# Kernel tuning notes

Hardware: AMD Instinct MI355X
Metric: run time of the kernel (lower is better)

The kernel has to match this reference:

```python
"""One inference step of a hybrid decoder layer stack (Hymba-style parallel head groups).

Each layer: x + W_o [ GLA_heads(RMSNorm(x)) ; ConformerConv_groups(RMSNorm(x)) ]  (one combined input
projection whose columns are partitioned between the two mixers, one output projection), then
x + SwiGLU(RMSNorm(x)).  A final RMSNorm ends the trunk.

Inputs:
  x_prompt   (BATCH, SEQ, D_MODEL)         new sequences, positions 0..SEQ-1
  x_sample   (DEC_BATCH, DEC_SEQ, D_MODEL) new tokens at positions PAST_LEN..PAST_LEN+DEC_SEQ-1
  state_gla  (DEPTH, DEC_BATCH, N_HEADS_A, HEAD_K, HEAD_V)  GLA recurrent matrix state
  state_conv (DEPTH, DEC_BATCH, CONV_W-1, D_CONV)           last CONV_W-1 GLU outputs (depthwise conv input)
  weights (leading DEPTH axis except norm_final)
Outputs (tuple):
  y_prompt          (BATCH, SEQ, D_MODEL)
  y_sample          (DEC_BATCH, DEC_SEQ, D_MODEL)
  new_gla_prompt    (DEPTH, BATCH, N_HEADS_A, HEAD_K, HEAD_V)
  new_conv_prompt   (DEPTH, BATCH, CONV_W-1, D_CONV)
  new_gla_sample    (DEPTH, DEC_BATCH, N_HEADS_A, HEAD_K, HEAD_V)
  new_conv_sample   (DEPTH, DEC_BATCH, CONV_W-1, D_CONV)
"""
import jax, jax.numpy as jnp
from jax import lax
import numpy as np

D_MODEL = 2048
BATCH = 4
SEQ = 2048
DEPTH = 1
DEC_BATCH = 128
DEC_SEQ = 1

D_MIX = D_MODEL
D_A = D_MIX // 2
D_CONV = D_MIX - D_A
N_HEADS_A = 4
HEAD_V = D_A // N_HEADS_A
D_K = D_A // 2
HEAD_K = D_K // N_HEADS_A
GATE_RANK = 16
GATE_NORM = 16.0
CHUNK = 16
CONV_W = 31
D_FF = ((8 * D_MODEL // 3 + 255) // 256) * 256
IN_SIZES = (D_K, D_K, D_A, GATE_RANK, D_A, 2 * D_CONV)
IN_COLS = sum(IN_SIZES)
IN_SPLITS = tuple(int(s) for s in np.cumsum(IN_SIZES)[:-1])
RMS_EPS = 1e-6
LN_EPS = 1e-5


def rmsnorm(x, g):
    xf = x.astype(jnp.float32)
    y = xf * lax.rsqrt(jnp.mean(xf * xf, axis=-1, keepdims=True) + RMS_EPS)
    return (y * g.astype(jnp.float32)).astype(x.dtype)


def layernorm(x, g, b):
    xf = x.astype(jnp.float32)
    mu = jnp.mean(xf, axis=-1, keepdims=True)
    xc = xf - mu
    y = xc * lax.rsqrt(jnp.mean(xc * xc, axis=-1, keepdims=True) + LN_EPS)
    return (y * g.astype(jnp.float32) + b.astype(jnp.float32)).astype(x.dtype)


def gla_recurrence(q, k, v, log_a, s0):
    """Per-token gated linear attention S_t = diag(a_t) S_{t-1} + k_t^T v_t, o_t = q_t S_t,
    evaluated in chunks of CHUNK tokens (exact per-token causality inside each chunk).
    q,k,log_a: (B,T,H,DK); v: (B,T,H,DV); s0: (B,H,DK,DV). Returns o (B,T,H,DV) f32, S (B,H,DK,DV) f32."""
    B, T, H, DK = q.shape
    DV = v.shape[-1]
    n = -(-T // CHUNK)
    pad = n * CHUNK - T
    padf = lambda a: jnp.pad(a.astype(jnp.float32), ((0, 0), (0, pad), (0, 0), (0, 0)))
    to_chunks = lambda a: padf(a).reshape(B, n, CHUNK, H, a.shape[-1]).transpose(1, 0, 3, 2, 4)
    qc, kc, vc, gc = to_chunks(q), to_chunks(k), to_chunks(v), to_chunks(log_a)
    causal = jnp.tril(jnp.ones((CHUNK, CHUNK), dtype=bool))[:, :, None]

    def step(S, inp):
        qi, ki, vi, gi = inp
        b = jnp.cumsum(gi, axis=-2)
        diff = b[..., :, None, :] - b[..., None, :, :]
        decay = jnp.exp(jnp.where(causal, diff, -jnp.inf))
        A = jnp.einsum('bhid,bhjd,bhijd->bhij', qi, ki, decay)
        o = jnp.einsum('bhij,bhjv->bhiv', A, vi) + jnp.einsum('bhid,bhdv->bhiv', qi * jnp.exp(b), S)
        b_last = b[..., -1:, :]
        S = jnp.exp(b_last[..., 0, :])[..., None] * S + jnp.einsum(
            'bhjd,bhjv->bhdv', ki * jnp.exp(b_last - b), vi)
        return S, o

    S, o = lax.scan(step, s0.astype(jnp.float32), (qc, kc, vc, gc))
    o = o.transpose(1, 0, 3, 2, 4).reshape(B, n * CHUNK, H, DV)[:, :T]
    return o, S


def causal_depthwise_conv(u, buf, w, b):
    """u: (B,T,C) new rows; buf: (B,CONV_W-1,C) previous rows; w: (CONV_W,C); b: (C,)."""
    full = jnp.concatenate([buf.astype(u.dtype), u], axis=1)
    y = lax.conv_general_dilated(
        full, w.astype(u.dtype)[:, None, :], window_strides=(1,), padding='VALID',
        dimension_numbers=('NWC', 'WIO', 'NWC'), feature_group_count=u.shape[-1])
    return y + b.astype(u.dtype), full[:, -(CONV_W - 1):]


def hybrid_layer(x, s_gla, s_conv, norm_mix, w_in, w_gate_up, b_gate, gla_norm,
                 conv_w, conv_b, conv_ln_g, conv_ln_b, w_out, norm_ffn, w_ffn_in, w_ffn_out):
    B, T, _ = x.shape
    h = rmsnorm(x, norm_mix)
    z = h @ w_in
    q, k, v, g_lr, g_out, u = jnp.split(z, IN_SPLITS, axis=-1)
    q = q.reshape(B, T, N_HEADS_A, HEAD_K) * (HEAD_K ** -0.5)
    k = k.reshape(B, T, N_HEADS_A, HEAD_K)
    v = v.reshape(B, T, N_HEADS_A, HEAD_V)
    gate_logit = (g_lr @ w_gate_up + b_gate).astype(jnp.float32)
    log_a = (jax.nn.log_sigmoid(gate_logit) / GATE_NORM).reshape(B, T, N_HEADS_A, HEAD_K)
    o, S_new = gla_recurrence(q, k, v, log_a, s_gla)
    o = rmsnorm(o, gla_norm) * jax.nn.silu(g_out.reshape(B, T, N_HEADS_A, HEAD_V).astype(jnp.float32))
    o_a = o.reshape(B, T, D_A).astype(x.dtype)
    ua, ug = jnp.split(u, 2, axis=-1)
    glu = ua * jax.nn.sigmoid(ug)
    c, conv_buf_new = causal_depthwise_conv(glu, s_conv, conv_w, conv_b)
    c = jax.nn.silu(layernorm(c, conv_ln_g, conv_ln_b))
    x = x + jnp.concatenate([o_a, c], axis=-1) @ w_out
    hf = rmsnorm(x, norm_ffn) @ w_ffn_in
    f_gate, f_up = jnp.split(hf, 2, axis=-1)
    x = x + (jax.nn.silu(f_gate) * f_up) @ w_ffn_out
    return x, S_new.astype(x.dtype), conv_buf_new.astype(x.dtype)


def setup_inputs(seed: int = 0) -> dict:
    key = jax.random.key(seed)
    ks = jax.random.split(key, 20)
    nrm = lambda k, shape, s: jax.random.normal(k, shape, jnp.float32) * s
    return {
        "x_prompt": nrm(ks[0], (BATCH, SEQ, D_MODEL), 1.0),
        "x_sample": nrm(ks[1], (DEC_BATCH, DEC_SEQ, D_MODEL), 1.0),
        "state_gla": nrm(ks[2], (DEPTH, DEC_BATCH, N_HEADS_A, HEAD_K, HEAD_V), 0.5),
        "state_conv": nrm(ks[3], (DEPTH, DEC_BATCH, CONV_W - 1, D_CONV), 0.5),
        "norm_mix": 1.0 + nrm(ks[4], (DEPTH, D_MODEL), 0.02),
        "w_in": nrm(ks[5], (DEPTH, D_MODEL, IN_COLS), D_MODEL ** -0.5),
        "w_gate_up": nrm(ks[6], (DEPTH, GATE_RANK, D_K), GATE_RANK ** -0.5),
        "b_gate": nrm(ks[7], (DEPTH, D_K), 0.1),
        "gla_norm": 1.0 + nrm(ks[8], (DEPTH, HEAD_V), 0.02),
        "conv_w": nrm(ks[9], (DEPTH, CONV_W, D_CONV), CONV_W ** -0.5),
        "conv_b": nrm(ks[10], (DEPTH, D_CONV), 0.01),
        "conv_ln_g": 1.0 + nrm(ks[11], (DEPTH, D_CONV), 0.02),
        "conv_ln_b": nrm(ks[12], (DEPTH, D_CONV), 0.01),
        "w_out": nrm(ks[13], (DEPTH, D_MIX, D_MODEL), D_MIX ** -0.5),
        "norm_ffn": 1.0 + nrm(ks[14], (DEPTH, D_MODEL), 0.02),
        "w_ffn_in": nrm(ks[15], (DEPTH, D_MODEL, 2 * D_FF), D_MODEL ** -0.5),
        "w_ffn_out": nrm(ks[16], (DEPTH, D_FF, D_MODEL), D_FF ** -0.5),
        "norm_final": 1.0 + nrm(ks[17], (D_MODEL,), 0.02),
    }


def reference(x_prompt, x_sample, state_gla, state_conv, norm_mix, w_in, w_gate_up, b_gate,
              gla_norm, conv_w, conv_b, conv_ln_g, conv_ln_b, w_out, norm_ffn, w_ffn_in,
              w_ffn_out, norm_final):
    yp, ys = x_prompt, x_sample
    bp = x_prompt.shape[0]
    gla_p, conv_p, gla_s, conv_s = [], [], [], []
    for l in range(DEPTH):
        params = (norm_mix[l], w_in[l], w_gate_up[l], b_gate[l], gla_norm[l], conv_w[l], conv_b[l],
                  conv_ln_g[l], conv_ln_b[l], w_out[l], norm_ffn[l], w_ffn_in[l], w_ffn_out[l])
        s0 = jnp.zeros((bp, N_HEADS_A, HEAD_K, HEAD_V), jnp.float32)
        c0 = jnp.zeros((bp, CONV_W - 1, D_CONV), x_prompt.dtype)
        yp, sp, cp = hybrid_layer(yp, s0, c0, *params)
        ys, ss, cs = hybrid_layer(ys, state_gla[l], state_conv[l], *params)
        gla_p.append(sp)
        conv_p.append(cp)
        gla_s.append(ss)
        conv_s.append(cs)
    yp = rmsnorm(yp, norm_final)
    ys = rmsnorm(ys, norm_final)
    return (yp, ys, jnp.stack(gla_p), jnp.stack(conv_p), jnp.stack(gla_s), jnp.stack(conv_s))
```

## Files before the change

### kernel.hip

```cpp
#include <hip/hip_runtime.h>
#include <cstdio>
#include <cstdint>
constexpr int PG8_DUMMY = 0;
namespace pg8 {
#define PG8_LAS __attribute__((address_space(3)))
typedef unsigned short bf16_t;
typedef short bf16x8 __attribute__((ext_vector_type(8)));
typedef float f32x4 __attribute__((ext_vector_type(4)));
typedef unsigned u32x4 __attribute__((ext_vector_type(4)));
constexpr int BM = 256, BK = 64, HALF = 128, HTB = HALF * BK * 2  , STAGE_BYTES = 8 * HTB, NXCD = 8, WGM = 8;

__host__ __device__ __forceinline__ int lds_byte(int r, int c) { const int st = (r >> 4) * 2 + (c >> 5), rr = r & 15, cc = c & 31, ob = rr * 64 + cc * 2; return st * 1024 + (ob ^ (((ob >> 9) & 1) << 5)); }
__host__ __device__ __forceinline__ void stage_rc(int b, int& R, int& C) { const int st = b / 1024, sb = b % 1024, swz = sb ^ (((sb >> 9) & 1) << 5); R = (st >> 1) * 16 + swz / 64; C = (st & 1) * 32 + (swz % 64) / 2; }
__host__ __device__ __forceinline__ int perm32(int rho) { const int n = rho >> 4, i = rho & 15; return 8 * (i >> 2) + 4 * n + (i & 3); }

struct Unit { int pm, pn, k0, nk, mode, slot; };
struct Gemm { const bf16_t* A; const bf16_t* Bt; int M, N, K; };

struct StaticOrder {
    static constexpr bool SK = false;
    int nM, nN, nwg, G, c;
    __host__ __device__ __forceinline__ void init(int M, int N, int G_, int c_) { nM = M / BM; nN = N / BM; nwg = nM * nN; G = G_; c = c_; }
    __host__ __device__ __forceinline__ bool next(int i, Unit& u) const {
        const long L = (long)i * G + c; const bool ok = L < nwg;
        int wgid = ok ? (int)L : 0; { const int q = nwg / NXCD, r = nwg % NXCD, xcd = wgid % NXCD, off = wgid / NXCD; wgid = (xcd < r ? xcd * (q + 1) : r * (q + 1) + (xcd - r) * q) + off; }
        const int nig = WGM * nN, gid = wgid / nig, fm = gid * WGM, gsz = (nM - fm) < WGM ? (nM - fm) : WGM;
        u.pm = fm + ((wgid % nig) % gsz); u.pn = (wgid % nig) / gsz; return ok;
    }
    __device__ __forceinline__ void a_ready(const Unit&) const {}
    __device__ __forceinline__ void done(const Unit&) const {}
};
__device__ __forceinline__ unsigned cvt_pk_bf16(float lo, float hi) { unsigned r; asm volatile("v_cvt_pk_bf16_f32 %0, %1, %2" : "=v"(r) : "v"(lo), "v"(hi)); return r; }
typedef float f32x2 __attribute__((ext_vector_type(2)));
typedef unsigned u32x2v __attribute__((ext_vector_type(2)));
__device__ __forceinline__ float silu_f(float x) { return x * __builtin_amdgcn_rcpf(1.0f + __expf(-x)); }
struct EpiStoreBf16 {
    static constexpr bool PERM = true, AFTER_DRAIN = false;
    bf16_t* O; int ldc;
    __device__ __forceinline__ void operator()(const f32x4 (&acc)[2][2][4][2], const Unit& u, int wr, int wc, int fr, int fq) const {
        const int row0 = u.pm * BM + wr * 64 + fr, col0 = u.pn * BM + wc * 32 + 8 * fq;
#pragma unroll
        for (int ai = 0; ai < 2; ++ai)
#pragma unroll
            for (int m = 0; m < 4; ++m) { bf16_t* rowp = O + (size_t)(row0 + ai * HALF + m * 16) * ldc + col0;
#pragma unroll
                for (int bj = 0; bj < 2; ++bj) { const f32x4 v0 = acc[ai][bj][m][0], v1 = acc[ai][bj][m][1];
                    u32x4 w; w.x = cvt_pk_bf16(v0[0], v0[1]); w.y = cvt_pk_bf16(v0[2], v0[3]); w.z = cvt_pk_bf16(v1[0], v1[1]); w.w = cvt_pk_bf16(v1[2], v1[3]);
                    *(u32x4*)(rowp + bj * HALF) = w; } }
    }
};
struct EpiSwiglu {
    static constexpr bool PERM = true, AFTER_DRAIN = false;
    bf16_t* O; int ldc;
    __device__ __forceinline__ void operator()(const f32x4 (&acc)[2][2][4][2], const Unit& u, int wr, int wc, int fr, int fq) const {
        const int row0 = u.pm * BM + wr * 64 + fr, col0 = u.pn * HALF + wc * 32 + 8 * fq;
#pragma unroll
        for (int ai = 0; ai < 2; ++ai)
#pragma unroll
            for (int m = 0; m < 4; ++m) { bf16_t* rowp = O + (size_t)(row0 + ai * HALF + m * 16) * ldc + col0;
                float h[8];
#pragma unroll
                for (int n = 0; n < 2; ++n)
#pragma unroll
                    for (int e = 0; e < 4; ++e) h[4 * n + e] = silu_f(acc[ai][0][m][n][e]) * acc[ai][1][m][n][e];
                u32x4 w; w.x = cvt_pk_bf16(h[0], h[1]); w.y = cvt_pk_bf16(h[2], h[3]); w.z = cvt_pk_bf16(h[4], h[5]); w.w = cvt_pk_bf16(h[6], h[7]);
                *(u32x4*)rowp = w; }
    }
};
struct EpiResF32 {
    static constexpr bool PERM = false, AFTER_DRAIN = false;
    const float* base0; const float* base1; float* out; int ldc, msplit, mreal; float* part;
    __device__ __forceinline__ void operator()(const f32x4 (&acc)[2][2][4][2], const Unit& u, int wr, int wc, int fr, int fq) const {
        const int row0 = u.pm * BM + wr * 64 + fr, col0 = u.pn * BM + wc * 32 + 4 * fq;
#pragma unroll
        for (int ai = 0; ai < 2; ++ai)
#pragma unroll
            for (int m = 0; m < 4; ++m) { const int row = row0 + ai * HALF + m * 16;
                if (row < mreal) {
                    const float* bp = (row < msplit ? base0 + (size_t)row * ldc : base1 + (size_t)(row - msplit) * ldc) + col0; float* op = out + (size_t)row * ldc + col0;
                    f32x4 b[2][2];
#pragma unroll
                    for (int bj = 0; bj < 2; ++bj)
#pragma unroll
                        for (int n = 0; n < 2; ++n) b[bj][n] = *(const f32x4*)(bp + bj * HALF + n * 16);
#pragma unroll
                    for (int bj = 0; bj < 2; ++bj)
#pragma unroll
                        for (int n = 0; n < 2; ++n) *(f32x4*)(op + bj * HALF + n * 16) = b[bj][n] + acc[ai][bj][m][n];
                } }
    }
    __device__ __forceinline__ void partial(const f32x4 (&acc)[2][2][4][2], const Unit& u, int wr, int wc, int fr, int fq) const {
        float* pp = part + ((size_t)u.slot * HALF + wr * 64 + fr) * ldc + u.pn * BM + wc * 32 + 4 * fq;
#pragma unroll
        for (int m = 0; m < 4; ++m)
#pragma unroll
            for (int bj = 0; bj < 2; ++bj)
#pragma unroll
                for (int n = 0; n < 2; ++n) *(f32x4*)(pp + (size_t)(m * 16) * ldc + bj * HALF + n * 16) = acc[0][bj][m][n];
    }
};
struct TailSplitOrder : StaticOrder {
    static constexpr bool SK = true;
    int nkp, npieces, ntfull;
    __device__ __forceinline__ void init_ts(int Mfull, int N, int K, int G_, int c_, int nkp_) { init(Mfull, N, G_, c_); ntfull = K / BK; nkp = nkp_; npieces = nN * (ntfull / nkp_); }
    __device__ __forceinline__ bool next(int i, Unit& u) const {
        Unit t; t.pm = 0; t.pn = 0;
        const bool full = StaticOrder::next(i, t);
        const long p = (long)i * G + c - nwg; const bool piece = !full && p >= 0 && p < npieces;
        const int pp = piece ? (int)p : 0, ks = pp / nN;
        u.pm = full ? t.pm : nM; u.pn = full ? t.pn : pp - ks * nN; u.slot = full ? 0 : ks; u.k0 = full ? 0 : ks * nkp; u.nk = full ? ntfull : nkp; u.mode = full ? 0 : 3;
        return full || piece;
    }
};
#ifndef SKT_PUB
#define SKT_PUB 1
#endif
#ifndef SKT_COMB
#define SKT_COMB 1
#endif
template <class Epi, class Sched, bool ALIGN_EPI = false, bool SP2 = false>
__device__ __forceinline__ void gemm_phase(PG8_LAS unsigned char* lds, const Gemm g, const Sched& S, const Epi& E) {
    const int tid = threadIdx.x, wid = __builtin_amdgcn_readfirstlane(tid >> 6), lane = tid & 63, wr = wid >> 2, wc = wid & 3, fr = lane & 15, fq = lane >> 4;
    const int K = g.K, nt = K / BK;
    unsigned voffA[2], voffB[2];
#pragma unroll
    for (int i = 0; i < 2; ++i) { int R, C; stage_rc(tid * 16 + i * 8192, R, C); const int Rb = Epi::PERM ? ((R & ~31) + perm32(R & 31)) : R;
        voffA[i] = (unsigned)(R * K + C) * 2u; voffB[i] = (unsigned)(Rb * K + C) * 2u; }
    const size_t kstep = (size_t)(BK * 2);
    const size_t hstep = (size_t)HALF * K * 2;
    const size_t tstep = 2 * hstep;
    const unsigned ldsw = (unsigned)wid * 1024u;
    const int aoff = lds_byte(wr * 64 + fr, fq * 8), boff = lds_byte(wc * 32 + fr, fq * 8);
#define PG8_SA(b, h) (((b) * 2 + (h)) * HTB)
#define PG8_SB(b, h) ((4 + (b) * 2 + (h)) * HTB)
#define PG8_STAGE(bufoff, gbase, voff) do { _Pragma("unroll") for (int _i = 0; _i < 2; ++_i) \
        __builtin_amdgcn_global_load_lds((const unsigned*)((const char*)(gbase) + (voff)[_i]), (PG8_LAS unsigned*)(lds + (bufoff) + ldsw + _i * 8192), 16, 0, 0); } while (0)
#define PG8_LDA(dst, b, h) do { _Pragma("unroll") for (int m = 0; m < 4; ++m) _Pragma("unroll") for (int k = 0; k < 2; ++k) dst[m][k] = *(const PG8_LAS bf16x8*)(lds + PG8_SA(b, h) + aoff + m * 2048 + k * 1024); } while (0)
#define PG8_LDB(dst, b, h) do { _Pragma("unroll") for (int n = 0; n < 2; ++n) _Pragma("unroll") for (int k = 0; k < 2; ++k) dst[n][k] = *(const PG8_LAS bf16x8*)(lds + PG8_SB(b, h) + boff + n * 2048 + k * 1024); } while (0)
#define PG8_MMA(ai, bj, At, Bt) do { __builtin_amdgcn_s_setprio(1); _Pragma("unroll") for (int m = 0; m < 4; ++m) _Pragma("unroll") for (int n = 0; n < 2; ++n) _Pragma("unroll") for (int k = 0; k < 2; ++k) \
        acc[ai][bj][m][n] = __builtin_amdgcn_mfma_f32_16x16x32_bf16(Bt[n][k], At[m][k], acc[ai][bj][m][n], 0, 0, 0); __builtin_amdgcn_s_setprio(0); } while (0)
#define PG8_WAIT_V(n) asm volatile("s_waitcnt vmcnt(" #n ")" ::: "memory")
#define PG8_WAIT_L(n) asm volatile("s_waitcnt lgkmcnt(" #n ")" ::: "memory")
#define PG8_BAR __builtin_amdgcn_s_barrier()
#define PG8_SCHED __builtin_amdgcn_sched_barrier(0)
    Unit cur, nxt; int ui = 0;
    if (!S.next(0, cur)) return;
    if constexpr (!Sched::SK) { cur.k0 = 0; cur.nk = nt; cur.mode = 0; cur.slot = 0; }
    f32x4 acc[2][2][4][2];
#pragma unroll
    for (int a = 0; a < 2; ++a)
#pragma unroll
        for (int b = 0; b < 2; ++b)
#pragma unroll
            for (int m = 0; m < 4; ++m)
#pragma unroll
                for (int n = 0; n < 2; ++n) acc[a][b][m][n] = (f32x4){0.f, 0.f, 0.f, 0.f};
    bf16x8 At[4][2], B0[2][2], B1[2][2];
    const char* cA = (const char*)g.A + (size_t)cur.pm * tstep + (size_t)cur.k0 * kstep; const char* cB = (const char*)g.Bt + (size_t)cur.pn * tstep + (size_t)cur.k0 * kstep;
    S.a_ready(cur);
    if constexpr (SP2) {
        PG8_STAGE(PG8_SB(0, 0), cB, voffB); PG8_STAGE(PG8_SB(0, 1), cB + hstep, voffB); PG8_STAGE(PG8_SA(0, 0), cA, voffA); PG8_STAGE(PG8_SA(0, 1), cA + hstep, voffA);
        if (wr == 1) PG8_BAR;
        PG8_WAIT_V(2); PG8_BAR;
        PG8_STAGE(PG8_SB(1, 0), cB + kstep, voffB); PG8_STAGE(PG8_SA(1, 0), cA + kstep, voffA); PG8_STAGE(PG8_SB(1, 1), cB + hstep + kstep, voffB);
        PG8_WAIT_V(6); PG8_BAR;
    } else {
        PG8_STAGE(PG8_SB(0, 0), cB, voffB); PG8_STAGE(PG8_SA(0, 0), cA, voffA); PG8_STAGE(PG8_SB(0, 1), cB + hstep, voffB); PG8_STAGE(PG8_SA(0, 1), cA + hstep, voffA);
        if (wr == 1) PG8_BAR;
        PG8_WAIT_V(4); PG8_BAR;
        PG8_STAGE(PG8_SB(1, 0), cB + kstep, voffB); PG8_STAGE(PG8_SA(1, 0), cA + kstep, voffA); PG8_STAGE(PG8_SB(1, 1), cB + hstep + kstep, voffB);
        PG8_WAIT_V(6); PG8_BAR;
    }
    for (;;) {
        const bool has_next = S.next(ui + 1, nxt);
        if constexpr (!Sched::SK) { nxt.k0 = 0; nxt.nk = nt; nxt.mode = 0; nxt.slot = 0; }
        const int ntc = cur.nk;
        const char* nA = has_next ? (const char*)g.A + (size_t)nxt.pm * tstep + (size_t)nxt.k0 * kstep : cA; const char* nB = has_next ? (const char*)g.Bt + (size_t)nxt.pn * tstep + (size_t)nxt.k0 * kstep : cB;
        for (int t = 0; t < ntc; t += 2) {
            const bool last = (t == ntc - 2);
            const char* a1 = cA + (size_t)(t + 1) * kstep;
            const char* a2 = last ? nA : cA + (size_t)(t + 2) * kstep; const char* b2 = last ? nB : cB + (size_t)(t + 2) * kstep;
            const char* a3 = a2 + kstep; const char* b3 = b2 + kstep;
            if (last && has_next) S.a_ready(nxt);
            if constexpr (SP2) {
            PG8_LDB(B0, 0, 0); PG8_LDB(B1, 0, 1); PG8_SCHED; PG8_LDA(At, 0, 0); PG8_STAGE(PG8_SA(1, 1), a1 + hstep, voffA);
            PG8_WAIT_V(8); PG8_WAIT_L(0); PG8_BAR; PG8_MMA(0, 0, At, B0); PG8_MMA(0, 1, At, B1); PG8_BAR; PG8_SCHED;
            PG8_LDA(At, 0, 1); PG8_STAGE(PG8_SB(0, 0), b2, voffB); PG8_STAGE(PG8_SB(0, 1), b2 + hstep, voffB); PG8_STAGE(PG8_SA(0, 0), a2, voffA);
            PG8_WAIT_V(8); PG8_WAIT_L(0); PG8_BAR; PG8_MMA(1, 0, At, B0); PG8_MMA(1, 1, At, B1); PG8_BAR; PG8_SCHED;
            PG8_LDB(B0, 1, 0); PG8_LDB(B1, 1, 1); PG8_SCHED; PG8_LDA(At, 1, 0); PG8_STAGE(PG8_SA(0, 1), a2 + hstep, voffA);
            PG8_WAIT_V(8); PG8_WAIT_L(0); PG8_BAR; PG8_MMA(0, 0, At, B0); PG8_MMA(0, 1, At, B1); PG8_BAR; PG8_SCHED;
            PG8_LDA(At, 1, 1); PG8_STAGE(PG8_SB(1, 0), b3, voffB); PG8_STAGE(PG8_SB(1, 1), b3 + hstep, voffB); PG8_STAGE(PG8_SA(1, 0), a3, voffA);
            PG8_WAIT_V(8); PG8_WAIT_L(0); PG8_BAR; PG8_MMA(1, 0, At, B0); PG8_MMA(1, 1, At, B1); PG8_BAR; PG8_SCHED;
            } else {
            PG8_LDB(B0, 0, 0); PG8_SCHED; PG8_LDA(At, 0, 0); PG8_STAGE(PG8_SA(1, 1), a1 + hstep, voffA);
            PG8_WAIT_L(8); PG8_BAR; PG8_WAIT_L(0); PG8_MMA(0, 0, At, B0); PG8_BAR; PG8_SCHED;
            PG8_LDB(B1, 0, 1); PG8_STAGE(PG8_SB(0, 0), b2, voffB);
            PG8_BAR; PG8_WAIT_L(0); PG8_MMA(0, 1, At, B1); PG8_BAR;
            PG8_LDA(At, 0, 1); PG8_STAGE(PG8_SA(0, 0), a2, voffA);
            PG8_BAR; PG8_WAIT_L(0); PG8_MMA(1, 0, At, B0); PG8_BAR; PG8_SCHED;
            PG8_STAGE(PG8_SB(0, 1), b2 + hstep, voffB);
            PG8_WAIT_V(6); PG8_BAR; PG8_MMA(1, 1, At, B1); PG8_BAR;
            PG8_LDB(B0, 1, 0); PG8_SCHED; PG8_LDA(At, 1, 0); PG8_STAGE(PG8_SA(0, 1), a2 + hstep, voffA);
            PG8_WAIT_L(8); PG8_BAR; PG8_WAIT_L(0); PG8_MMA(0, 0, At, B0); PG8_BAR; PG8_SCHED;
            PG8_LDB(B1, 1, 1); PG8_STAGE(PG8_SB(1, 0), b3, voffB);
            PG8_BAR; PG8_WAIT_L(0); PG8_MMA(0, 1, At, B1); PG8_BAR;
            PG8_LDA(At, 1, 1); PG8_STAGE(PG8_SA(1, 0), a3, voffA);
            PG8_BAR; PG8_WAIT_L(0); PG8_MMA(1, 0, At, B0); PG8_BAR; PG8_SCHED;
            PG8_STAGE(PG8_SB(1, 1), b3 + hstep, voffB);
            PG8_WAIT_V(6); PG8_BAR; PG8_MMA(1, 1, At, B1); PG8_BAR;
            }
        }
        if constexpr (ALIGN_EPI) { if (wr == 0) PG8_BAR; }
        if constexpr (!Epi::AFTER_DRAIN) {
            if constexpr (Sched::SK) { if (cur.mode == 3) E.partial(acc, cur, wr, wc, fr, fq); else E(acc, cur, wr, wc, fr, fq); }
            else E(acc, cur, wr, wc, fr, fq);
            S.done(cur); }
        if (!has_next) break;
#pragma unroll
        for (int a = 0; a < 2; ++a)
#pragma unroll
            for (int b = 0; b < 2; ++b)
#pragma unroll
                for (int m = 0; m < 4; ++m)
#pragma unroll
                    for (int n = 0; n < 2; ++n) acc[a][b][m][n] = (f32x4){0.f, 0.f, 0.f, 0.f};
        cur = nxt; cA = nA; cB = nB; ++ui;
        if constexpr (ALIGN_EPI) { if (wr == 1) PG8_BAR; }
    }
    PG8_WAIT_V(0);
    if constexpr (!ALIGN_EPI) { if (wr == 0) PG8_BAR; }
    PG8_BAR;
    if constexpr (Epi::AFTER_DRAIN) { E.fused(acc, cur, wr, wc, fr, fq, lds, wid, lane); S.done(cur); }
#undef PG8_SA
#undef PG8_SB
#undef PG8_STAGE
#undef PG8_LDA
#undef PG8_LDB
#undef PG8_MMA
#undef PG8_WAIT_V
#undef PG8_WAIT_L
#undef PG8_BAR
#undef PG8_SCHED
}
}

constexpr int NWAVES = 8;
constexpr int DM = 2048, MP = 8192, MS = 128, MR = MP + MS  , MPAD = 8448  , SEQ = 2048, NB = 4;
constexpr int NH = 4, HK = 128, HV = 256, DK = 512, DA = 1024, DC_ = 1024, GR = 16, CW = 31, DFF = 5632;
constexpr int N1 = 5136, N1P = 5376;
constexpr int ZQ = 0, ZK = 512, ZV = 1024, ZGO = 2048, ZUA = 3072, ZUG = 4096, ZGL = 5120;
constexpr int CH = 64, NCH = SEQ / CH;
constexpr float RMS_EPS = 1e-6f, LN_EPS = 1e-5f;
constexpr size_t O_YP = 0, O_YS = (size_t)MP * DM, O_GP = O_YS + (size_t)MS * DM, O_CP = O_GP + (size_t)NB * NH * HK * HV, O_GS = O_CP + (size_t)NB * 30 * DC_,
                 O_CS = O_GS + (size_t)MS * NH * HK * HV, O_END = O_CS + (size_t)MS * 30 * DC_;
constexpr size_t MiB = 1u << 20;
constexpr size_t WS_CTL = 0, CTL_ZERO_BYTES = 1 * MiB;
constexpr size_t WS_W1 = 2 * MiB;
constexpr size_t WS_W2 = 23 * MiB;
constexpr size_t WS_W3 = 31 * MiB;
constexpr size_t WS_W4 = 75 * MiB;
constexpr size_t WS_H = 97 * MiB;
constexpr size_t WS_QT = WS_H, WS_KH = WS_H + 8 * MiB, WS_VT = WS_H + 16 * MiB;
constexpr size_t WS_Z = 130 * MiB;
constexpr size_t WS_MIX = 217 * MiB;
constexpr size_t WS_HID = 130 * MiB;
constexpr size_t WS_END = 250 * MiB;
static_assert(WS_Z + (size_t)MPAD * N1P * 2 <= WS_MIX && WS_HID + (size_t)MPAD * DFF * 2 <= WS_END && WS_W1 + (size_t)N1P * DM * 2 <= WS_W2 && WS_W3 + (size_t)2 * DFF * DM * 2 <= WS_W4 && WS_W4 + (size_t)DM * DFF * 2 <= WS_H, "d_ws map");
constexpr size_t DO_O32 = 0, DO_AM = 32 * MiB, DO_DC = 36 * MiB;
constexpr int CW_TMO = 0, CW_BAR = 4096, CW_SK2 = 16384, CW_SK4 = 16384 + 264 * 64;
constexpr size_t WS_SK2 = WS_Z, WS_SK4 = WS_W1;
static_assert((size_t)32 * 128 * DM * 4 <= WS_MIX - WS_Z && WS_SK4 + (size_t)44 * 128 * DM * 4 <= WS_W4, "K-split slabs");
constexpr int RING_OFF = 0, RING_BYTES = 131072;
constexpr int LDSCTL_OFF = RING_BYTES, MISC_OFF = LDSCTL_OFF + 320;
constexpr int LDS_BYTES = 147456;

#define GAS __attribute__((address_space(1)))
#define LAS __attribute__((address_space(3)))
typedef unsigned short bf16;
typedef unsigned v4u __attribute__((ext_vector_type(4)));
typedef unsigned v2u __attribute__((ext_vector_type(2)));
typedef float f32x4 __attribute__((ext_vector_type(4)));
typedef float f32x2 __attribute__((ext_vector_type(2)));
typedef short bf16x8 __attribute__((ext_vector_type(8)));
typedef GAS unsigned gu32;
typedef GAS unsigned long long gu64;
#define RLX_AGENT __ATOMIC_RELAXED, __HIP_MEMORY_SCOPE_AGENT
#define LDS_WAIT() asm volatile("s_waitcnt lgkmcnt(0)" ::: "memory")
#define VM_WAIT() asm volatile("s_waitcnt vmcnt(0)" ::: "memory")
__device__ __forceinline__ unsigned f2bf(float f) { unsigned u = __builtin_bit_cast(unsigned, f); return (u + 0x7fffu + ((u >> 16) & 1u)) >> 16; }
__device__ __forceinline__ unsigned pk2(float lo, float hi) { return f2bf(lo) | (f2bf(hi) << 16); }
__device__ __forceinline__ float bf2f(unsigned short b) { return __builtin_bit_cast(float, (unsigned)b << 16); }
__device__ __forceinline__ float bflo(unsigned w) { return __builtin_bit_cast(float, w << 16); }
__device__ __forceinline__ float bfhi(unsigned w) { return __builtin_bit_cast(float, w & 0xffff0000u); }
__device__ __forceinline__ float sigmoid_f(float x) { return __builtin_amdgcn_rcpf(1.0f + __expf(-x)); }
__device__ __forceinline__ float silu_f(float x) { return x * sigmoid_f(x); }
__device__ __forceinline__ float logsigmoid_f(float x) { return fminf(x, 0.f) - log1pf(__expf(-fabsf(x))); }
#define XB_TMO      128
#define XB_XCNT(j)  (256  + 64 * (j))
#define XB_XSUB(j)  (1280 + 64 * (j))
#define XB_XGEN(j)  (2304 + 64 * (j))
#define XB_TOP      3328
#define XB_TOPGEN   3392
#define XCD_BAR_WORDS 3456
#define XB_SPIN_CAP (1u << 18)

__device__ __forceinline__ unsigned xb_ld(unsigned* p)              { return __hip_atomic_load(p, __ATOMIC_RELAXED, __HIP_MEMORY_SCOPE_AGENT); }
__device__ __forceinline__ unsigned xb_add(unsigned* p, unsigned v) { return __hip_atomic_fetch_add(p, v, __ATOMIC_RELAXED, __HIP_MEMORY_SCOPE_AGENT); }
__device__ __forceinline__ unsigned xb_xcc_id() { return (unsigned)__builtin_amdgcn_s_getreg((3 << 11) | 20) & 0xFu; }
#define XB_SPIN(cond, bar) do { unsigned _sp = 0; while (cond) { __builtin_amdgcn_s_sleep(1); \
    if ((++_sp & 255u) == 0u) { if (xb_ld(&(bar)[XB_TMO])) break; if (_sp > XB_SPIN_CAP) { atomicAdd(&(bar)[XB_TMO], 1u); break; } } } } while (0)

struct XcdBarrier {
    unsigned* bar; unsigned x;
    volatile LAS unsigned* st;
};

__device__ __forceinline__ XcdBarrier xcd_barrier_post(unsigned* bar, volatile LAS unsigned* st) {
    XcdBarrier b; b.bar = bar; b.x = xb_xcc_id(); b.st = st;
    if (threadIdx.x == 0) (void)xb_add(&bar[XB_XCNT(b.x)], 1u);
    return b;
}
__device__ __forceinline__ void xcd_barrier_complete(unsigned* bar, unsigned x, unsigned& nloc, unsigned& nx) {
    const unsigned G = gridDim.x * gridDim.y * gridDim.z;
    unsigned sum, cnt, mine, sp = 0u;
    for (;;) {
        sum = 0u; cnt = 0u; mine = 0u;
#pragma unroll
        for (unsigned j = 0; j < 16; ++j) { const unsigned c = xb_ld(&bar[XB_XCNT(j)]); sum += c; cnt += (c > 0u) ? 1u : 0u; mine = (j == x) ? c : mine; }
        if (sum == G) break;
        __builtin_amdgcn_s_sleep(1);
        if ((++sp & 255u) == 0u) { if (xb_ld(&bar[XB_TMO])) break; if (sp > XB_SPIN_CAP) { atomicAdd(&bar[XB_TMO], 1u); break; } }
    }
    nloc = mine > 0u ? mine : 1u; nx = cnt > 0u ? cnt : 1u;
}

__device__ __forceinline__ void xcd_barrier(const XcdBarrier& b) {
    asm volatile("s_waitcnt vmcnt(0)" ::: "memory");
    __syncthreads();
    if (threadIdx.x == 0) {
        unsigned* bar = b.bar;
        __builtin_amdgcn_s_waitcnt(0);
        unsigned nloc = b.st[0], nx = b.st[1];
        if (nloc == 0u) { xcd_barrier_complete(bar, b.x, nloc, nx); b.st[0] = nloc; b.st[1] = nx; }
        const unsigned old = xb_add(&bar[XB_XSUB(b.x)], 1u);
        const unsigned gen = old / nloc;
        if (old + 1u == (gen + 1u) * nloc) {
            __builtin_amdgcn_fence(__ATOMIC_RELEASE, "agent");
            asm volatile("s_waitcnt vmcnt(0)" ::: "memory");
            const unsigned og = xb_add(&bar[XB_TOP], 1u);
            const unsigned tg = og / nx;
            if (og + 1u == (tg + 1u) * nx) xb_add(&bar[XB_TOPGEN], 1u);
            else XB_SPIN(xb_ld(&bar[XB_TOPGEN]) == tg, bar);
            __builtin_amdgcn_fence(__ATOMIC_ACQUIRE, "agent");
            xb_add(&bar[XB_XGEN(b.x)], 1u);
            asm volatile("s_waitcnt vmcnt(0)" ::: "memory");
        } else {
            XB_SPIN(xb_ld(&bar[XB_XGEN(b.x)]) == gen, bar);
            __builtin_amdgcn_fence(__ATOMIC_ACQUIRE, "agent");
            asm volatile("s_waitcnt vmcnt(0)" ::: "memory");
        }
    }
    __syncthreads();
}
struct Args { const float* in[18]; float* out; unsigned char* ws; int ph_lo, ph_hi; };
#define P_xp (A.in[0])
#define P_xs (A.in[1])
#define P_sgla (A.in[2])
#define P_sconv (A.in[3])
#define P_norm_mix (A.in[4])
#define P_w_in (A.in[5])
#define P_wgu (A.in[6])
#define P_bgate (A.in[7])
#define P_gla_norm (A.in[8])
#define P_conv_w (A.in[9])
#define P_conv_b (A.in[10])
#define P_ln_g (A.in[11])
#define P_ln_b (A.in[12])
#define P_w_out (A.in[13])
#define P_norm_ffn (A.in[14])
#define P_w_ffn_in (A.in[15])
#define P_w_ffn_out (A.in[16])
#define P_norm_final (A.in[17])
#define P_W1t ((bf16*)(A.ws + WS_W1))
#define P_W2t ((bf16*)(A.ws + WS_W2))
#define P_W3t ((bf16*)(A.ws + WS_W3))
#define P_W4t ((bf16*)(A.ws + WS_W4))
#define P_H ((bf16*)(A.ws + WS_H))
#define P_Z ((bf16*)(A.ws + WS_Z))
#define P_MIX ((bf16*)(A.ws + WS_MIX))
#define P_HID ((bf16*)(A.ws + WS_HID))
#define P_QT ((bf16*)(A.ws + WS_QT))
#define P_KH ((bf16*)(A.ws + WS_KH))
#define P_VT ((bf16*)(A.ws + WS_VT))
#define P_out (A.out)
#define P_O32 ((float*)((unsigned char*)A.out + DO_O32))
#define P_AM ((bf16*)((unsigned char*)A.out + DO_AM))
#define P_DCb ((float*)((unsigned char*)A.out + DO_DC))

struct Frame {
    LAS unsigned char* lds;
    volatile LAS unsigned* MISC;
    gu32* ctl;
    int tid, lane, wave, vcu, G;
};
__device__ __forceinline__ float wave_sum(float v) {
#pragma unroll
    for (int o = 1; o < 64; o <<= 1) v += __shfl_xor(v, o);
    return v;
}
__device__ __forceinline__ float dot4(f32x4 a, f32x4 b) { return (a.x * b.x + a.y * b.y) + (a.z * b.z + a.w * b.w); }

template <int MAP> __device__ __forceinline__ int srccol(int n) {
    if (MAP == 1) return n < 2048 ? n : (n < 5120 ? n + 16 : (n < 5136 ? n - 3072 : -1));
    if (MAP == 3) { const int t = n >> 8, r = n & 255; return r < 128 ? 128 * t + r : DFF + 128 * t + (r - 128); }
    return n;
}
template <int MAP> __device__ __forceinline__ void p0_transpose_item(const float* W, int K, int Nsrc, int Ndst, bf16* WT, LAS float* scr, int item, int lane) {
    const int nblk = Ndst / 32, kb = item / nblk, nb = item % nblk, k0 = 64 * kb, n0 = 32 * nb;
    const int sc = srccol<MAP>(n0 + (lane & 31));
    const float* src = W + (size_t)k0 * Nsrc + (sc >= 0 ? sc : 0);
#pragma unroll 8
    for (int i = 0; i < 32; ++i) { const int kk = 2 * i + (lane >> 5); const float v = src[(size_t)kk * Nsrc]; scr[kk * 33 + (lane & 31)] = sc >= 0 ? v : 0.f; }
    LDS_WAIT(); asm volatile("" ::: "memory");
    const int c = lane & 7;
#pragma unroll
    for (int j = 0; j < 4; ++j) { const int n = (lane >> 3) + 8 * j; const LAS float* s = scr + (8 * c) * 33 + n;
        v4u o; o.x = pk2(s[0 * 33], s[1 * 33]); o.y = pk2(s[2 * 33], s[3 * 33]); o.z = pk2(s[4 * 33], s[5 * 33]); o.w = pk2(s[6 * 33], s[7 * 33]);
        *(GAS v4u*)(WT + (size_t)(n0 + n) * K + k0 + 8 * c) = o; }
    LDS_WAIT(); asm volatile("" ::: "memory");
}
__device__ __forceinline__ void rms_row_to_bf16(const float* xrow, const float* gain, bf16* orow, int lane, const float* part = nullptr, int ns = 0, size_t pstride = 0, float* xout = nullptr) {
    const GAS f32x4* xr = (const GAS f32x4*)xrow + lane; const GAS f32x4* gr = (const GAS f32x4*)gain + lane;
    f32x4 v[8]; float s = 0.f;
#pragma unroll
    for (int j = 0; j < 8; ++j) v[j] = xr[64 * j];
    for (int k = 0; k < ns; k += 2) {
        const GAS f32x4* pr0 = (const GAS f32x4*)(part + (size_t)k * pstride) + lane; const GAS f32x4* pr1 = (const GAS f32x4*)(part + (size_t)(k + 1) * pstride) + lane;
        f32x4 t0[8], t1[8];
#pragma unroll
        for (int j = 0; j < 8; ++j) { t0[j] = pr0[64 * j]; t1[j] = pr1[64 * j]; }
#pragma unroll
        for (int j = 0; j < 8; ++j) v[j] += t0[j] + t1[j]; }
    if (xout) { GAS f32x4* xo = (GAS f32x4*)xout + lane;
#pragma unroll
        for (int j = 0; j < 8; ++j) xo[64 * j] = v[j]; }
#pragma unroll
    for (int j = 0; j < 8; ++j) s += dot4(v[j], v[j]);
    const float rstd = 1.0f / sqrtf(wave_sum(s) * (1.f / DM) + RMS_EPS);
    GAS v2u* o8 = (GAS v2u*)orow + lane;
#pragma unroll
    for (int j = 0; j < 8; ++j) { const f32x4 g = gr[64 * j]; v2u o; o.x = pk2(v[j].x * rstd * g.x, v[j].y * rstd * g.y); o.y = pk2(v[j].z * rstd * g.z, v[j].w * rstd * g.w); o8[64 * j] = o; }
}
__device__ __forceinline__ void rms_row_inplace(float* xrow, const float* gain, int lane, const float* part = nullptr, int ns = 0, size_t pstride = 0) {
    GAS f32x4* xr = (GAS f32x4*)xrow + lane; const GAS f32x4* gr = (const GAS f32x4*)gain + lane;
    f32x4 v[8]; float s = 0.f;
#pragma unroll
    for (int j = 0; j < 8; ++j) v[j] = xr[64 * j];
    for (int k = 0; k < ns; k += 2) {
        const GAS f32x4* pr0 = (const GAS f32x4*)(part + (size_t)k * pstride) + lane; const GAS f32x4* pr1 = (const GAS f32x4*)(part + (size_t)(k + 1) * pstride) + lane;
        f32x4 t0[8], t1[8];
#pragma unroll
        for (int j = 0; j < 8; ++j) { t0[j] = pr0[64 * j]; t1[j] = pr1[64 * j]; }
#pragma unroll
        for (int j = 0; j < 8; ++j) v[j] += t0[j] + t1[j]; }
#pragma unroll
    for (int j = 0; j < 8; ++j) s += dot4(v[j], v[j]);
    const float rstd = 1.0f / sqrtf(wave_sum(s) * (1.f / DM) + RMS_EPS);
#pragma unroll
    for (int j = 0; j < 8; ++j) { const f32x4 g = gr[64 * j]; xr[64 * j] = v[j] * rstd * g; }
}
template <int NS> __device__ __forceinline__ void sample_row_unit(const float* base, const float* part, size_t pstride, const float* gain, float* xout, bf16* obf, float* of32, LAS float* red, int wave, int lane) {
    const int col = 256 * wave + 4 * lane;
    f32x4 v = *(const GAS f32x4*)(base + col);
    f32x4 t[NS];
#pragma unroll
    for (int k = 0; k < NS; ++k) t[k] = *(const GAS f32x4*)(part + (size_t)k * pstride + col);
#pragma unroll
    for (int k = 0; k < NS; ++k) v += t[k];
    if (xout) *(GAS f32x4*)(xout + col) = v;
    const float s = wave_sum(dot4(v, v));
    if (lane == 0) red[wave] = s;
    __syncthreads();
    float tot = 0.f;
#pragma unroll
    for (int w = 0; w < 8; ++w) tot += red[w];
    const float rstd = 1.0f / sqrtf(tot * (1.f / DM) + RMS_EPS);
    const f32x4 g = *(const GAS f32x4*)(gain + col); const f32x4 r = v * rstd * g;
    if (obf) { v2u o; o.x = pk2(r.x, r.y); o.y = pk2(r.z, r.w); *(GAS v2u*)(obf + col) = o; }
    if (of32) *(GAS f32x4*)(of32 + col) = r;
    __syncthreads();
}
__device__ __forceinline__ void p0_prologue(Frame& F, const Args& A) {
    LAS float* scr = (LAS float*)(F.lds + RING_OFF + F.wave * 16384);
    const int gw = F.vcu * NWAVES + F.wave, NGW = F.G * NWAVES;
    constexpr int I_1 = (DM / 64) * (N1P / 32), I_2 = (DM / 64) * (DM / 32), I_3 = (DM / 64) * (2 * DFF / 32), I_4 = (DFF / 64) * (DM / 32);
    constexpr int NITEMS = I_1 + I_2 + I_3 + I_4;
    for (int it = gw; it < NITEMS; it += NGW) {
        int r = it;
        if (r < I_1) { p0_transpose_item<1>(P_w_in, DM, N1, N1P, P_W1t, scr, r, F.lane); continue; } r -= I_1;
        if (r < I_2) { p0_transpose_item<0>(P_w_out, DM, DM, DM, P_W2t, scr, r, F.lane); continue; } r -= I_2;
        if (r < I_3) { p0_transpose_item<3>(P_w_ffn_in, DM, 2 * DFF, 2 * DFF, P_W3t, scr, r, F.lane); continue; } r -= I_3;
        p0_transpose_item<0>(P_w_ffn_out, DFF, DM, DM, P_W4t, scr, r, F.lane);
    }
    for (int m = gw; m < MPAD; m += NGW) {
        if (m < MR) rms_row_to_bf16(m < MP ? P_xp + (size_t)m * DM : P_xs + (size_t)(m - MP) * DM, P_norm_mix, P_H + (size_t)m * DM, F.lane);
        else { GAS v4u* o = (GAS v4u*)(P_H + (size_t)m * DM) + F.lane;
#pragma unroll
            for (int j = 0; j < 4; ++j) o[64 * j] = (v4u){0u, 0u, 0u, 0u}; }
    }
}

__device__ __forceinline__ void gla_prep_unit(Frame& F, const Args& A, int bh, int c) {
    const int tid = F.tid, b = bh >> 2, h = bh & 3, row0 = b * SEQ + c * CH;
    LAS float* GL = (LAS float*)(F.lds + RING_OFF);
    LAS float* BL = (LAS float*)(F.lds + RING_OFF + 4608);
    LAS bf16* QS = (LAS bf16*)(F.lds + RING_OFF + 8192);
    LAS bf16* KS = (LAS bf16*)(F.lds + RING_OFF + 25600);
    LAS bf16* VR = (LAS bf16*)(F.lds + RING_OFF + 43008);
    const size_t uc = (size_t)bh * NCH + c;
    const bf16* Zc = P_Z + (size_t)row0 * N1P;
    {
        v4u pq[2], pk[2], pv[4];
#pragma unroll
        for (int k = 0; k < 2; ++k) { const int p = tid + 512 * k, i = p >> 4, ch = p & 15;
            pq[k] = *(const GAS v4u*)(Zc + (size_t)i * N1P + ZQ + h * HK + 8 * ch); pk[k] = *(const GAS v4u*)(Zc + (size_t)i * N1P + ZK + h * HK + 8 * ch); }
#pragma unroll
        for (int k = 0; k < 4; ++k) { const int p = tid + 512 * k, i = p >> 5, ch = p & 31; pv[k] = *(const GAS v4u*)(Zc + (size_t)i * N1P + ZV + h * HV + 8 * ch); }
        v4u pg = (v4u){0u, 0u, 0u, 0u};
        if (tid < 128) pg = *(const GAS v4u*)(Zc + (size_t)(tid >> 1) * N1P + ZGL + 8 * (tid & 1));
#pragma unroll
        for (int k = 0; k < 2; ++k) { const int p = tid + 512 * k, i = p >> 4, ch = p & 15; *(LAS v4u*)(QS + i * 136 + 8 * ch) = pq[k]; *(LAS v4u*)(KS + i * 136 + 8 * ch) = pk[k]; }
#pragma unroll
        for (int k = 0; k < 4; ++k) { const int p = tid + 512 * k, i = p >> 5, ch = p & 31; *(LAS v4u*)(VR + i * 264 + 8 * ch) = pv[k]; }
        if (tid < 128) { LAS float* gp = GL + (tid >> 1) * 17 + 8 * (tid & 1);
            gp[0] = bflo(pg.x); gp[1] = bfhi(pg.x); gp[2] = bflo(pg.y); gp[3] = bfhi(pg.y); gp[4] = bflo(pg.z); gp[5] = bfhi(pg.z); gp[6] = bflo(pg.w); gp[7] = bfhi(pg.w); }
    }
    const int d = tid & 127, g = tid >> 7;
    float wg[16];
#pragma unroll
    for (int r = 0; r < 16; ++r) wg[r] = P_wgu[r * DK + h * HK + d];
    const float bg = P_bgate[h * HK + d];
    __syncthreads();
    float bcum[16]; float run = 0.f;
#pragma unroll
    for (int ii = 0; ii < 16; ++ii) { const int i = g * 16 + ii; float x = bg;
#pragma unroll
        for (int r = 0; r < 16; ++r) x += GL[i * 17 + r] * wg[r];
        run += logsigmoid_f(x) * (1.0f / 16.0f); bcum[ii] = run; }
    BL[g * 128 + d] = run;
    __syncthreads();
    float off = 0.f, tot = 0.f;
#pragma unroll
    for (int gg = 0; gg < 4; ++gg) { const float t = BL[gg * 128 + d]; off += (gg < g) ? t : 0.f; tot += t; }
    const float scale = 0.08838834764831845f;
    unsigned khw[8];
#pragma unroll
    for (int ii = 0; ii < 16; ++ii) { const int i = g * 16 + ii; const float bb = bcum[ii] + off;
        const float q = bf2f(QS[i * 136 + d]) * scale * __expf(bb);
        const float kv = bf2f(KS[i * 136 + d]);
        const unsigned qb = f2bf(q), ktb = f2bf(kv * __expf(-bb)), khb = f2bf(kv * __expf(tot - bb));
        QS[i * 136 + d] = (bf16)qb; KS[i * 136 + d] = (bf16)ktb;
        if (ii & 1) khw[ii >> 1] |= khb << 16; else khw[ii >> 1] = khb; }
    { GAS v4u* kp = (GAS v4u*)(P_KH + (uc * 128 + d) * 64 + g * 16);
      kp[0] = (v4u){khw[0], khw[1], khw[2], khw[3]}; kp[1] = (v4u){khw[4], khw[5], khw[6], khw[7]}; }
    if (g == 0) P_DCb[uc * 128 + d] = __expf(tot);
    { const int n = tid & 255, jh = tid >> 8; unsigned vw[16];
#pragma unroll
      for (int jj = 0; jj < 32; ++jj) { const unsigned v = VR[(32 * jh + jj) * 264 + n];
          if (jj & 1) vw[jj >> 1] |= v << 16; else vw[jj >> 1] = v; }
      GAS v4u* vp = (GAS v4u*)(P_VT + (uc * 256 + n) * 64 + 32 * jh);
#pragma unroll
      for (int k = 0; k < 4; ++k) vp[k] = (v4u){vw[4 * k], vw[4 * k + 1], vw[4 * k + 2], vw[4 * k + 3]}; }
    __syncthreads();
    {
#pragma unroll
        for (int k = 0; k < 2; ++k) { const int p = tid + 512 * k, i = p >> 4, s = (p >> 2) & 3, fq = p & 3;
            const v2u lo = *(const LAS v2u*)(QS + i * 136 + 32 * s + 4 * fq), hi = *(const LAS v2u*)(QS + i * 136 + 32 * s + 16 + 4 * fq);
            *(GAS v4u*)(P_QT + (uc * 64 + i) * 128 + 32 * s + 8 * fq) = (v4u){lo.x, lo.y, hi.x, hi.y}; }
    }
    { const int fr = F.lane & 15, fq = F.lane >> 4;
#pragma unroll
      for (int tt = 0; tt < 2; ++tt) { const int id = 2 * F.wave + tt, it = id >> 2, jt = id & 3;
          f32x4 acc = (f32x4){0.f, 0.f, 0.f, 0.f};
          if (jt <= it) {
#pragma unroll
              for (int s = 0; s < 4; ++s) { const bf16x8 a = *(const LAS bf16x8*)(KS + (jt * 16 + fr) * 136 + 32 * s + 8 * fq); const bf16x8 bq = *(const LAS bf16x8*)(QS + (it * 16 + fr) * 136 + 32 * s + 8 * fq);
                  acc = __builtin_amdgcn_mfma_f32_16x16x32_bf16(a, bq, acc, 0, 0, 0); } }
          const int i = it * 16 + fr, j0 = jt * 16 + 4 * fq;
#pragma unroll
          for (int r = 0; r < 4; ++r) if (j0 + r > i) acc[r] = 0.f;
          v2u o; o.x = pk2(acc[0], acc[1]); o.y = pk2(acc[2], acc[3]);
          *(GAS v2u*)(P_AM + (uc * 64 + i) * 64 + j0) = o; } }
    __syncthreads();
}
__device__ __forceinline__ void ln_silu_row(const LAS float* cs, const float* lng, const float* lnb, bf16* orow, int lane) {
    f32x4 x[4]; float s = 0.f;
#pragma unroll
    for (int j = 0; j < 4; ++j) { x[j] = *(const LAS f32x4*)(cs + 256 * j + 4 * lane); s += (x[j].x + x[j].y) + (x[j].z + x[j].w); }
    const float mean = wave_sum(s) * (1.f / DC_); float q = 0.f;
#pragma unroll
    for (int j = 0; j < 4; ++j) { x[j] = x[j] - mean; q += dot4(x[j], x[j]); }
    const float rstd = 1.0f / sqrtf(wave_sum(q) * (1.f / DC_) + LN_EPS);
#pragma unroll
    for (int j = 0; j < 4; ++j) { const f32x4 g = *(const GAS f32x4*)(lng + 256 * j + 4 * lane), bb = *(const GAS f32x4*)(lnb + 256 * j + 4 * lane);
        const f32x4 y = x[j] * rstd * g + bb; v2u o; o.x = pk2(silu_f(y.x), silu_f(y.y)); o.y = pk2(silu_f(y.z), silu_f(y.w));
        *(GAS v2u*)(orow + 256 * j + 4 * lane) = o; }
}
__device__ __forceinline__ void conv_prompt_unit(Frame& F, const Args& A, int b, int tb) {
    LAS float* CS = (LAS float*)(F.lds + RING_OFF);
    const int t0 = tb * 16, c = 2 * F.tid;
    f32x2 wt[31];
#pragma unroll
    for (int w = 0; w < 31; ++w) wt[w] = *(const GAS f32x2*)(P_conv_w + w * DC_ + c);
    const f32x2 bias = *(const GAS f32x2*)(P_conv_b + c);
    f32x2 acc[16];
#pragma unroll
    for (int tt = 0; tt < 16; ++tt) acc[tt] = bias;
#pragma unroll
    for (int r = 0; r < 46; ++r) { const int t = t0 - 30 + r, tc = t < 0 ? 0 : t; const bf16* zr = P_Z + (size_t)(b * SEQ + tc) * N1P;
        const unsigned ua = *(const GAS unsigned*)(zr + ZUA + c), ug = *(const GAS unsigned*)(zr + ZUG + c);
        const float m = t >= 0 ? 1.f : 0.f;
        f32x2 g; g.x = m * bflo(ua) * sigmoid_f(bflo(ug)); g.y = m * bfhi(ua) * sigmoid_f(bfhi(ug));
#pragma unroll
        for (int tt = 0; tt < 16; ++tt) { if (r - tt >= 0 && r - tt < 31) acc[tt] += g * wt[(r - tt >= 0 && r - tt < 31) ? r - tt : 0]; }
        if ((r & 3) == 3) { asm volatile("" ::: "memory"); __builtin_amdgcn_sched_barrier(0); }
    }
#pragma unroll
    for (int tt = 0; tt < 16; ++tt) *(LAS f32x2*)(CS + tt * 1024 + c) = acc[tt];
    __syncthreads();
#pragma unroll
    for (int k = 0; k < 2; ++k) { const int tt = 2 * F.wave + k; ln_silu_row(CS + tt * 1024, P_ln_g, P_ln_b, P_MIX + (size_t)(b * SEQ + t0 + tt) * DM + DA, F.lane); }
    __syncthreads();
}
__device__ __forceinline__ void conv_state_prompt_row(Frame& F, const Args& A, int b, int rr) {
    const bf16* zr = P_Z + (size_t)(b * SEQ + SEQ - 30 + rr) * N1P; float* orow = P_out + O_CP + ((size_t)b * 30 + rr) * DC_;
#pragma unroll
    for (int j = 0; j < 4; ++j) { const int c = 256 * j + 4 * F.lane; const v2u ua = *(const GAS v2u*)(zr + ZUA + c), ug = *(const GAS v2u*)(zr + ZUG + c);
        f32x4 g; g.x = bflo(ua.x) * sigmoid_f(bflo(ug.x)); g.y = bfhi(ua.x) * sigmoid_f(bfhi(ug.x)); g.z = bflo(ua.y) * sigmoid_f(bflo(ug.y)); g.w = bfhi(ua.y) * sigmoid_f(bfhi(ug.y));
        *(GAS f32x4*)(orow + c) = g; }
}
__device__ __forceinline__ void conv_sample_unit(Frame& F, const Args& A, int b) {
    LAS float* CS = (LAS float*)(F.lds + RING_OFF);
    const bf16* zr = P_Z + (size_t)(MP + b) * N1P;
    const int c = 2 * F.tid;
    f32x2 acc = *(const GAS f32x2*)(P_conv_b + c);
    f32x2 hv[30];
#pragma unroll
    for (int w = 0; w < 30; ++w) hv[w] = *(const GAS f32x2*)(P_sconv + ((size_t)b * 30 + w) * DC_ + c);
    const unsigned ua = *(const GAS unsigned*)(zr + ZUA + c), ug = *(const GAS unsigned*)(zr + ZUG + c);
#pragma unroll
    for (int w = 0; w < 30; ++w) { acc += hv[w] * *(const GAS f32x2*)(P_conv_w + w * DC_ + c); if (w >= 1) *(GAS f32x2*)(P_out + O_CS + ((size_t)b * 30 + (w - 1)) * DC_ + c) = hv[w]; }
    f32x2 gl; gl.x = bflo(ua) * sigmoid_f(bflo(ug)); gl.y = bfhi(ua) * sigmoid_f(bfhi(ug));
    acc += gl * *(const GAS f32x2*)(P_conv_w + 30 * DC_ + c);
    *(GAS f32x2*)(P_out + O_CS + ((size_t)b * 30 + 29) * DC_ + c) = gl;
    *(LAS f32x2*)(CS + c) = acc;
    __syncthreads();
    if (F.wave == 0) ln_silu_row(CS, P_ln_g, P_ln_b, P_MIX + (size_t)(MP + b) * DM + DA, F.lane);
    __syncthreads();
}
__device__ __forceinline__ void gla_sample_item(Frame& F, const Args& A, int item) {
    const int b = item >> 2, h = item & 3, tid = F.tid;
    LAS float* AD = (LAS float*)(F.lds + RING_OFF);
    LAS float* KD = AD + 128; LAS float* QD = AD + 256; LAS float* VD = AD + 384;
    LAS float* OP = AD + 640;
    const bf16* zr = P_Z + (size_t)(MP + b) * N1P;
    const int n4 = 4 * F.lane;
    const float* Sin = P_sgla + (size_t)(b * NH + h) * HK * HV; float* Sout = P_out + O_GS + (size_t)(b * NH + h) * HK * HV;
    f32x4 s[16];
#pragma unroll
    for (int dd = 0; dd < 16; ++dd) s[dd] = *(const GAS f32x4*)(Sin + (size_t)(16 * F.wave + dd) * HV + n4);
    if (tid < 128) { const int d = tid; float x = P_bgate[h * HK + d];
#pragma unroll
        for (int r = 0; r < 16; ++r) x += bf2f(zr[ZGL + r]) * P_wgu[r * DK + h * HK + d];
        AD[d] = __expf(logsigmoid_f(x) * (1.0f / 16.0f)); KD[d] = bf2f(zr[ZK + h * HK + d]); QD[d] = bf2f(zr[ZQ + h * HK + d]) * 0.08838834764831845f; }
    else if (tid < 384) { const int n = tid - 128; VD[n] = bf2f(zr[ZV + h * HV + n]); }
    __syncthreads();
    const f32x4 v4 = *(const LAS f32x4*)(VD + n4);
    f32x4 oacc = (f32x4){0.f, 0.f, 0.f, 0.f};
#pragma unroll
    for (int dd = 0; dd < 16; ++dd) { const int d = 16 * F.wave + dd;
        const f32x4 sn = s[dd] * AD[d] + v4 * KD[d]; *(GAS f32x4*)(Sout + (size_t)d * HV + n4) = sn; oacc += sn * QD[d]; }
    *(LAS f32x4*)(OP + F.wave * 256 + n4) = oacc;
    __syncthreads();
    if (F.wave == 0) { f32x4 o4 = (f32x4){0.f, 0.f, 0.f, 0.f};
#pragma unroll
        for (int w = 0; w < 8; ++w) o4 += *(const LAS f32x4*)(OP + w * 256 + n4);
        const float rstd = 1.0f / sqrtf(wave_sum(dot4(o4, o4)) * (1.f / HV) + RMS_EPS);
        const f32x4 gn = *(const GAS f32x4*)(P_gla_norm + n4); const v2u go = *(const GAS v2u*)(zr + ZGO + h * HV + n4);
        v2u o; o.x = pk2(o4.x * rstd * gn.x * silu_f(bflo(go.x)), o4.y * rstd * gn.y * silu_f(bfhi(go.x))); o.y = pk2(o4.z * rstd * gn.z * silu_f(bflo(go.y)), o4.w * rstd * gn.w * silu_f(bfhi(go.y)));
        *(GAS v2u*)(P_MIX + (size_t)(MP + b) * DM + h * HV + n4) = o; }
    __syncthreads();
}
constexpr int SQ_AM = 0, SQ_QT = 9216, SQ_KH = 26624, SQ_VT = 45056, SQ_DC = 49664, SQ_BUF = 50176, SQ_NP = 2848, SQ_LT = 384;
__device__ __forceinline__ void seq_issue(v4u (&R)[8], const bf16* AMc, const bf16* QTc, const bf16* KHc, const bf16* VTc, const float* DCc, int lt) {
#pragma unroll
    for (int k = 0; k < 8; ++k) { const int P = lt + SQ_LT * k; const bf16* src = AMc;
        if (P < 512) src = AMc + (P >> 3) * 64 + (P & 7) * 8;
        else if (P < 1536) { const int q = P - 512; src = QTc + (q >> 4) * 128 + (q & 15) * 8; }
        else if (P < 2560) { const int q = P - 1536; src = KHc + (q >> 3) * 64 + (q & 7) * 8; }
        else if (P < 2816) { const int q = P - 2560; src = VTc + (q >> 3) * 64 + (q & 7) * 8; }
        else if (P < SQ_NP) { const int q = P - 2816; src = (const bf16*)DCc + q * 8; }
        R[k] = *(const GAS v4u*)src; }
}
__device__ __forceinline__ void seq_stash(const v4u (&R)[8], LAS unsigned char* buf, int lt) {
#pragma unroll
    for (int k = 0; k < 8; ++k) { const int P = lt + SQ_LT * k; int dst = 0;
        if (P < 512) dst = SQ_AM + (P >> 3) * 144 + (P & 7) * 16;
        else if (P < 1536) { const int q = P - 512; dst = SQ_QT + (q >> 4) * 272 + (q & 15) * 16; }
        else if (P < 2560) { const int q = P - 1536; dst = SQ_KH + (q >> 3) * 144 + (q & 7) * 16; }
        else if (P < 2816) { const int q = P - 2560; dst = SQ_VT + (q >> 3) * 144 + (q & 7) * 16; }
        else { const int q = P - 2816; dst = SQ_DC + q * 16; }
        if (P < SQ_NP) *(LAS v4u*)(buf + dst) = R[k]; }
}
__device__ __forceinline__ void gla_seq_wg(Frame& F, const Args& A, int item) {
    const int bh = item >> 3, grp = item & 7, b = bh >> 2, h = bh & 3, fr = F.lane & 15, fq = F.lane >> 4;
    LAS unsigned char* lds0 = F.lds + RING_OFF;
    const bool loader = F.wave >= 2; const int lt = F.tid - 128;
    const size_t uc0 = (size_t)bh * NCH;
    const bf16* AM0 = P_AM + uc0 * 64 * 64; const bf16* QT0 = P_QT + uc0 * 64 * 128; const bf16* KH0 = P_KH + uc0 * 128 * 64; const bf16* VT0 = P_VT + uc0 * 256 * 64 + (size_t)(grp * 32) * 64; const float* DC0 = P_DCb + uc0 * 128;
    v4u RA[8], RB[8];
    f32x4 S[8];
#pragma unroll
    for (int dt = 0; dt < 8; ++dt) S[dt] = (f32x4){0.f, 0.f, 0.f, 0.f};
#define SEQ_ISSUE(R, CC) do { const size_t o_ = (size_t)(CC); seq_issue(R, AM0 + o_ * 64 * 64, QT0 + o_ * 64 * 128, KH0 + o_ * 128 * 64, VT0 + o_ * 256 * 64, DC0 + o_ * 128, lt); } while (0)
    if (loader) { SEQ_ISSUE(RA, 0); SEQ_ISSUE(RB, 1); seq_stash(RA, lds0, lt); SEQ_ISSUE(RA, 2); }
    __syncthreads();
    const int n0 = grp * 32 + 16 * F.wave;
#define SEQ_COMPUTE(CC) do { \
            const LAS unsigned char* buf = lds0 + ((CC) & 1) * SQ_BUF; \
            bf16x8 vt[2]; \
_Pragma("unroll") \
            for (int ks = 0; ks < 2; ++ks) vt[ks] = *(const LAS bf16x8*)(buf + SQ_VT + (16 * F.wave + fr) * 144 + (32 * ks + 8 * fq) * 2); \
            f32x4 o[4]; \
_Pragma("unroll") \
            for (int m = 0; m < 4; ++m) { o[m] = (f32x4){0.f, 0.f, 0.f, 0.f}; \
_Pragma("unroll") \
                for (int ks = 0; ks < 2; ++ks) { const bf16x8 a = *(const LAS bf16x8*)(buf + SQ_AM + (16 * m + fr) * 144 + (32 * ks + 8 * fq) * 2); o[m] = __builtin_amdgcn_mfma_f32_16x16x32_bf16(vt[ks], a, o[m], 0, 0, 0); } } \
            bf16x8 sb[4]; \
_Pragma("unroll") \
            for (int s = 0; s < 4; ++s) { v4u w; w.x = pk2(S[2 * s][0], S[2 * s][1]); w.y = pk2(S[2 * s][2], S[2 * s][3]); w.z = pk2(S[2 * s + 1][0], S[2 * s + 1][1]); w.w = pk2(S[2 * s + 1][2], S[2 * s + 1][3]); sb[s] = __builtin_bit_cast(bf16x8, w); } \
_Pragma("unroll") \
            for (int m = 0; m < 4; ++m) \
_Pragma("unroll") \
                for (int s = 0; s < 4; ++s) { const bf16x8 a = *(const LAS bf16x8*)(buf + SQ_QT + (16 * m + fr) * 272 + (32 * s + 8 * fq) * 2); o[m] = __builtin_amdgcn_mfma_f32_16x16x32_bf16(sb[s], a, o[m], 0, 0, 0); } \
_Pragma("unroll") \
            for (int m = 0; m < 4; ++m) *(GAS f32x4*)(P_O32 + (size_t)(b * SEQ + (CC) * CH + 16 * m + fr) * DA + h * HV + n0 + 4 * fq) = o[m]; \
_Pragma("unroll") \
            for (int dt = 0; dt < 8; ++dt) { const f32x4 dc = *(const LAS f32x4*)(buf + SQ_DC + (16 * dt + 4 * fq) * 4); S[dt] = S[dt] * dc; \
_Pragma("unroll") \
                for (int ks = 0; ks < 2; ++ks) { const bf16x8 a = *(const LAS bf16x8*)(buf + SQ_KH + (16 * dt + fr) * 144 + (32 * ks + 8 * fq) * 2); S[dt] = __builtin_amdgcn_mfma_f32_16x16x32_bf16(a, vt[ks], S[dt], 0, 0, 0); } } \
        } while (0)
#pragma unroll 1
    for (int c = 0; c < NCH; c += 2) {
        if (loader) { seq_stash(RB, lds0 + SQ_BUF, lt); if (c + 3 < NCH) SEQ_ISSUE(RB, c + 3); }
        else SEQ_COMPUTE(c);
        __syncthreads();
        if (loader) { if (c + 2 < NCH) seq_stash(RA, lds0, lt); if (c + 4 < NCH) SEQ_ISSUE(RA, c + 4); }
        else SEQ_COMPUTE(c + 1);
        __syncthreads();
    }
#undef SEQ_COMPUTE
#undef SEQ_ISSUE
    if (!loader) {
#pragma unroll
        for (int dt = 0; dt < 8; ++dt)
#pragma unroll
            for (int r = 0; r < 4; ++r) P_out[O_GP + ((size_t)bh * HK + 16 * dt + 4 * fq + r) * HV + n0 + fr] = S[dt][r];
    }
}
__device__ __forceinline__ void gla_onorm_item(Frame& F, const Args& A, int row, int h) {
    const int n4 = 4 * F.lane;
    const f32x4 o4 = *(const GAS f32x4*)(P_O32 + (size_t)row * DA + h * HV + n4);
    const float rstd = 1.0f / sqrtf(wave_sum(dot4(o4, o4)) * (1.f / HV) + RMS_EPS);
    const f32x4 gn = *(const GAS f32x4*)(P_gla_norm + n4); const v2u go = *(const GAS v2u*)(P_Z + (size_t)row * N1P + ZGO + h * HV + n4);
    v2u o; o.x = pk2(o4.x * rstd * gn.x * silu_f(bflo(go.x)), o4.y * rstd * gn.y * silu_f(bfhi(go.x))); o.y = pk2(o4.z * rstd * gn.z * silu_f(bflo(go.y)), o4.w * rstd * gn.w * silu_f(bfhi(go.y)));
    *(GAS v2u*)(P_MIX + (size_t)row * DM + h * HV + n4) = o;
}
constexpr int NKP2 = 2, NKP4 = 4;

#ifdef EXTRA_PHASE
#define MK_N_LAUNCHES 10
#endif
#ifndef MK_N_LAUNCHES
#define MK_N_LAUNCHES 1
#endif
constexpr int N_PHASES = 10;
constexpr int N_LAUNCHES = MK_N_LAUNCHES;
__global__ void __launch_bounds__(NWAVES * 64, 2) hymba_fwd(Args args) {
    extern __shared__ __attribute__((aligned(16))) unsigned char lds[];
    Frame F;
    F.lds = (LAS unsigned char*)lds;
    F.MISC = (volatile LAS unsigned*)(F.lds + MISC_OFF);
    F.tid = threadIdx.x; F.lane = F.tid & 63; F.wave = __builtin_amdgcn_readfirstlane(F.tid >> 6);
    F.G = gridDim.x; { const int bx = blockIdx.x; F.vcu = (F.G % 8 == 0) ? (bx % 8) * (F.G / 8) + bx / 8 : bx; }
    const Args& A = args;
    F.ctl = (gu32*)(args.ws + WS_CTL);
    for (int u = F.tid; u < (LDS_BYTES - LDSCTL_OFF) / 4; u += NWAVES * 64) ((LAS unsigned*)(F.lds + LDSCTL_OFF))[u] = 0u;
    __syncthreads();
    XcdBarrier bar; bar.bar = (unsigned*)(F.ctl + CW_BAR); bar.x = 0; bar.st = nullptr;
    if (N_LAUNCHES == 1) bar = xcd_barrier_post((unsigned*)(F.ctl + CW_BAR), F.MISC + 8);
    const int lo = args.ph_lo, hi = args.ph_hi;
#ifndef REP_MASK
#define REP_MASK 0
#endif
#define REPS(k) (((REP_MASK >> (k)) & 1) ? 2 : 1)
#ifndef P2A_REP
#define P2A_REP 0
#endif
#ifndef P2A_MASK
#define P2A_MASK 15
#endif
#ifndef PH_MASK
#define PH_MASK 0x3ff
#endif
#define IN(k) (((PH_MASK >> (k)) & 1) && lo <= (k) && (k) < hi)
#define SEAM(k) do { if (IN(k) && IN((k) + 1)) xcd_barrier(bar); } while (0)
    const int gw = F.vcu * NWAVES + F.wave, NGW = F.G * NWAVES;

    if (IN(0)) for (int rep_ = 0; rep_ < REPS(0); ++rep_) { p0_prologue(F, A); }
    SEAM(0);
    if (IN(1)) for (int rep_ = 0; rep_ < REPS(1); ++rep_) {
        pg8::Gemm g{P_H, P_W1t, MPAD, N1P, DM}; pg8::StaticOrder S; S.init(MPAD, N1P, F.G, (int)blockIdx.x);
        pg8::EpiStoreBf16 E{P_Z, N1P};
        pg8::gemm_phase<pg8::EpiStoreBf16, pg8::StaticOrder, true, true>(F.lds + RING_OFF, g, S, E);
    }
    SEAM(1);
    if (IN(2)) for (int rep_ = 0; rep_ < REPS(2); ++rep_) {
        constexpr int U_PREP = NB * NH * NCH, U_CONVP = NB * (SEQ / 16), U_CONVS = MS;
        for (int q_ = 0; q_ < ((P2A_REP & 2) ? 2 : 1); ++q_) if (P2A_MASK & 2) { for (int r = F.vcu; r < U_PREP; r += F.G) gla_prep_unit(F, A, r / NCH, r % NCH); }
        for (int q_ = 0; q_ < ((P2A_REP & 4) ? 2 : 1); ++q_) if (P2A_MASK & 4) { for (int r = F.vcu; r < U_CONVP; r += F.G) conv_prompt_unit(F, A, r / (SEQ / 16), r % (SEQ / 16)); }
        { const int gw2 = F.vcu * NWAVES + F.wave; for (int r = gw2; r < NB * 30; r += F.G * NWAVES) conv_state_prompt_row(F, A, r / 30, r % 30); }
        for (int q_ = 0; q_ < ((P2A_REP & 8) ? 2 : 1); ++q_) if (P2A_MASK & 8) { for (int r = F.G - 1 - F.vcu; r < U_CONVS; r += F.G) conv_sample_unit(F, A, r); }
    }
    SEAM(2);
    if (IN(3)) for (int rep_ = 0; rep_ < REPS(3); ++rep_) {
        { const int bx = (int)blockIdx.x; if (bx < NB * NH * 8) gla_seq_wg(F, A, (bx & 7) * (NB * NH) + (bx >> 3));
          else { const int nrest = F.G - NB * NH * 8; for (int r = bx - NB * NH * 8; r < MS * NH; r += nrest) gla_sample_item(F, A, r); } }
    }
    SEAM(3);
    if (IN(4)) for (int rep_ = 0; rep_ < REPS(4); ++rep_) { for (int it = gw; it < MP * NH; it += NGW) gla_onorm_item(F, A, it >> 2, it & 3); }
    SEAM(4);
    if (IN(5)) for (int rep_ = 0; rep_ < REPS(5); ++rep_) {
        pg8::Gemm g{P_MIX, P_W2t, MPAD, DM, DM}; pg8::TailSplitOrder S; S.init_ts(MP, DM, DM, F.G, (int)blockIdx.x, NKP2);
        pg8::EpiResF32 E{P_xp, P_xs, P_out, DM, MP, MP, (float*)(A.ws + WS_SK2)};
        pg8::gemm_phase<pg8::EpiResF32, pg8::TailSplitOrder, true, true>(F.lds + RING_OFF, g, S, E);
    }
    SEAM(5);
    if (IN(6)) for (int rep_ = 0; rep_ < REPS(6); ++rep_) {
        for (int r = F.vcu; r < MS; r += F.G)
            sample_row_unit<(DM / 64) / NKP2>(P_xs + (size_t)r * DM, (const float*)(A.ws + WS_SK2) + (size_t)r * DM, (size_t)128 * DM, P_norm_ffn, P_out + (size_t)(MP + r) * DM, P_H + (size_t)(MP + r) * DM, nullptr, (LAS float*)(F.lds + RING_OFF), F.wave, F.lane);
        for (int m = NGW - 1 - gw; m < MP; m += NGW) rms_row_to_bf16(P_out + (size_t)m * DM, P_norm_ffn, P_H + (size_t)m * DM, F.lane); }
    SEAM(6);
    if (IN(7)) for (int rep_ = 0; rep_ < REPS(7); ++rep_) {
        pg8::Gemm g{P_H, P_W3t, MPAD, 2 * DFF, DM}; pg8::StaticOrder S; S.init(MPAD, 2 * DFF, F.G, (int)blockIdx.x);
        pg8::EpiSwiglu E{P_HID, DFF};
        pg8::gemm_phase<pg8::EpiSwiglu, pg8::StaticOrder, true, true>(F.lds + RING_OFF, g, S, E);
    }
    SEAM(7);
    if (IN(8)) for (int rep_ = 0; rep_ < REPS(8); ++rep_) {
        pg8::Gemm g{P_HID, P_W4t, MPAD, DM, DFF}; pg8::TailSplitOrder S; S.init_ts(MP, DM, DFF, F.G, (int)blockIdx.x, NKP4);
        pg8::EpiResF32 E{P_out, P_out, P_out, DM, MP, MP, (float*)(A.ws + WS_SK4)};
        pg8::gemm_phase<pg8::EpiResF32, pg8::TailSplitOrder, true, true>(F.lds + RING_OFF, g, S, E);
    }
    SEAM(8);
    if (IN(9)) for (int rep_ = 0; rep_ < REPS(9); ++rep_) {
        for (int r = F.vcu; r < MS; r += F.G)
            sample_row_unit<(DFF / 64) / NKP4>(P_out + (size_t)(MP + r) * DM, (const float*)(A.ws + WS_SK4) + (size_t)r * DM, (size_t)128 * DM, P_norm_final, nullptr, nullptr, P_out + (size_t)(MP + r) * DM, (LAS float*)(F.lds + RING_OFF), F.wave, F.lane);
        for (int m = NGW - 1 - gw; m < MP; m += NGW) rms_row_inplace(P_out + (size_t)m * DM, P_norm_final, F.lane); }
#undef IN
#undef SEAM
}

extern "C" void kernel_launch(void* const* d_in, const int* in_sizes, int n_in, void* d_out, int out_size, void* d_ws, size_t ws_size, hipStream_t stream) {
    static int grid = 0;
    if (grid == 0) {
        if (n_in != 18 || in_sizes[0] != MP * DM || (size_t)out_size != O_END || ws_size < WS_END) {
            fprintf(stderr, "kernel_launch: shape mismatch: n_in %d in0 %d out %d ws %zu (need %zu); nothing launched\n", n_in, n_in > 0 ? in_sizes[0] : -1, out_size, ws_size, (size_t)WS_END); grid = -1; return; }
        int dev = 0, cus = 0, per_cu = 0;
        if (hipGetDevice(&dev) != hipSuccess || hipDeviceGetAttribute(&cus, hipDeviceAttributeMultiprocessorCount, dev) != hipSuccess) { grid = -1; return; }
        if (hipFuncSetAttribute((const void*)hymba_fwd, hipFuncAttributeMaxDynamicSharedMemorySize, LDS_BYTES) != hipSuccess) { fprintf(stderr, "kernel_launch: hipFuncSetAttribute failed\n"); grid = -1; return; }
        if (hipOccupancyMaxActiveBlocksPerMultiprocessor(&per_cu, (const void*)hymba_fwd, NWAVES * 64, LDS_BYTES) != hipSuccess || per_cu < 1)
            fprintf(stderr, "kernel_launch: note: occupancy query reports %d workgroups per CU\n", per_cu);
        (void)hipGetLastError();
        grid = cus;
    }
    if (grid < 0) return;
    if (N_LAUNCHES == 1) { if (hipMemsetAsync((char*)d_ws + WS_CTL, 0, CTL_ZERO_BYTES, stream) != hipSuccess) return; }
    Args a{};
    for (int i = 0; i < 18; ++i) a.in[i] = (const float*)d_in[i];
    a.out = (float*)d_out; a.ws = (unsigned char*)d_ws;
    for (int li = 0; li < N_LAUNCHES; ++li) {
        a.ph_lo = (N_LAUNCHES == 1) ? 0 : li; a.ph_hi = (N_LAUNCHES == 1) ? N_PHASES : li + 1;
        hipLaunchKernelGGL(hymba_fwd, dim3(grid), dim3(NWAVES * 64), LDS_BYTES, stream, a);
        const hipError_t le = hipPeekAtLastError();
        if (le != hipSuccess) { fprintf(stderr, "kernel_launch: launch %d failed: %s\n", li, hipGetErrorName(le)); break; }
#ifdef EXTRA_PHASE
        if (N_LAUNCHES != 1 && li == EXTRA_PHASE) hipLaunchKernelGGL(hymba_fwd, dim3(grid), dim3(NWAVES * 64), LDS_BYTES, stream, a);
#endif
    }
}
```

Baseline: 1.019 ms.

## Fuse residual RMSNorm into out-proj and FFN-down GEMM epilogues; overlap weight transposes

```diff
diff --git a/kernel.hip b/kernel.hip
--- a/kernel.hip
+++ b/kernel.hip
@@ -35,7 +35,7 @@
 typedef unsigned u32x2v __attribute__((ext_vector_type(2)));
 __device__ __forceinline__ float silu_f(float x) { return x * __builtin_amdgcn_rcpf(1.0f + __expf(-x)); }
 struct EpiStoreBf16 {
-    static constexpr bool PERM = true, AFTER_DRAIN = false;
+    static constexpr bool PERM = true, AFTER_DRAIN = false, HAS_INIT = false;
     bf16_t* O; int ldc;
     __device__ __forceinline__ void operator()(const f32x4 (&acc)[2][2][4][2], const Unit& u, int wr, int wc, int fr, int fq) const {
         const int row0 = u.pm * BM + wr * 64 + fr, col0 = u.pn * BM + wc * 32 + 8 * fq;
@@ -50,7 +50,7 @@
     }
 };
 struct EpiSwiglu {
-    static constexpr bool PERM = true, AFTER_DRAIN = false;
+    static constexpr bool PERM = true, AFTER_DRAIN = false, HAS_INIT = false;
     bf16_t* O; int ldc;
     __device__ __forceinline__ void operator()(const f32x4 (&acc)[2][2][4][2], const Unit& u, int wr, int wc, int fr, int fq) const {
         const int row0 = u.pm * BM + wr * 64 + fr, col0 = u.pn * HALF + wc * 32 + 8 * fq;
@@ -68,8 +68,8 @@
     }
 };
 struct EpiResF32 {
-    static constexpr bool PERM = false, AFTER_DRAIN = false;
-    const float* base0; const float* base1; float* out; int ldc, msplit, mreal; float* part;
+    static constexpr bool PERM = false, AFTER_DRAIN = false, HAS_INIT = false;
+    const float* base0; const float* base1; float* out; int ldc, msplit, mreal; float* part; float sc;
     __device__ __forceinline__ void operator()(const f32x4 (&acc)[2][2][4][2], const Unit& u, int wr, int wc, int fr, int fq) const {
         const int row0 = u.pm * BM + wr * 64 + fr, col0 = u.pn * BM + wc * 32 + 4 * fq;
 #pragma unroll
@@ -86,7 +86,7 @@
 #pragma unroll
                     for (int bj = 0; bj < 2; ++bj)
 #pragma unroll
-                        for (int n = 0; n < 2; ++n) *(f32x4*)(op + bj * HALF + n * 16) = b[bj][n] + acc[ai][bj][m][n];
+                        for (int n = 0; n < 2; ++n) *(f32x4*)(op + bj * HALF + n * 16) = b[bj][n] + acc[ai][bj][m][n] * sc;
                 } }
     }
     __device__ __forceinline__ void partial(const f32x4 (&acc)[2][2][4][2], const Unit& u, int wr, int wc, int fr, int fq) const {
@@ -101,15 +101,141 @@
 };
 struct TailSplitOrder : StaticOrder {
     static constexpr bool SK = true;
-    int nkp, npieces, ntfull;
-    __device__ __forceinline__ void init_ts(int Mfull, int N, int K, int G_, int c_, int nkp_) { init(Mfull, N, G_, c_); ntfull = K / BK; nkp = nkp_; npieces = nN * (ntfull / nkp_); }
+    int nkp, npieces, ntfull; bool pieces_first;
+    __device__ __forceinline__ void init_ts(int Mfull, int N, int K, int G_, int c_, int nkp_, bool pf = false) { init(Mfull, N, G_, c_); ntfull = K / BK; nkp = nkp_; npieces = nN * (ntfull / nkp_); pieces_first = pf; }
     __device__ __forceinline__ bool next(int i, Unit& u) const {
+        const bool mine = pieces_first && c < npieces;
+        const int is = pieces_first ? (mine ? i - 1 : i) : i;
         Unit t; t.pm = 0; t.pn = 0;
-        const bool full = StaticOrder::next(i, t);
-        const long p = (long)i * G + c - nwg; const bool piece = !full && p >= 0 && p < npieces;
+        const bool full = (is >= 0) && StaticOrder::next(is, t);
+        const long p = pieces_first ? (long)c : (long)i * G + c - nwg; const bool piece = !full && (pieces_first ? (mine && i == 0) : (p >= 0 && p < npieces));
         const int pp = piece ? (int)p : 0, ks = pp / nN;
         u.pm = full ? t.pm : nM; u.pn = full ? t.pn : pp - ks * nN; u.slot = full ? 0 : ks; u.k0 = full ? 0 : ks * nkp; u.nk = full ? ntfull : nkp; u.mode = full ? 0 : 3;
         return full || piece;
+    }
+};
+struct RowStats {
+    float* xbuf; unsigned* cnt; float eps;
+    __device__ __forceinline__ void run(const f32x4 (&v)[2][2][4][2], const Unit& u, int wr, int wc, int fr, int fq, PG8_LAS unsigned char* lds, int wid, int lane) const {
+        PG8_LAS float* P = (PG8_LAS float*)lds;
+        PG8_LAS float* S = (PG8_LAS float*)(lds + 4096);
+#pragma unroll
+        for (int ai = 0; ai < 2; ++ai)
+#pragma unroll
+            for (int m = 0; m < 4; ++m) { float s = 0.f;
+#pragma unroll
+                for (int bj = 0; bj < 2; ++bj)
+#pragma unroll
+                    for (int n = 0; n < 2; ++n) { const f32x4 x = v[ai][bj][m][n]; s += (x[0] * x[0] + x[1] * x[1]) + (x[2] * x[2] + x[3] * x[3]); }
+                s += __shfl_xor(s, 16); s += __shfl_xor(s, 32);
+                if (fq == 0) P[(ai * HALF + wr * 64 + m * 16 + fr) * 4 + wc] = s; }
+        asm volatile("s_waitcnt lgkmcnt(0)" ::: "memory"); __builtin_amdgcn_s_barrier(); asm volatile("" ::: "memory");
+        const int row = wid * 32 + (lane & 31);
+        if (lane < 32) { const float t = (P[row * 4 + 0] + P[row * 4 + 1]) + (P[row * 4 + 2] + P[row * 4 + 3]);
+            __hip_atomic_store(xbuf + ((size_t)(u.pm * BM + row) * 8 + u.pn), t, __ATOMIC_RELAXED, __HIP_MEMORY_SCOPE_AGENT); }
+        asm volatile("s_waitcnt vmcnt(0)" ::: "memory");
+        if (lane == 0) __hip_atomic_fetch_add(cnt + 64 * u.pm, 1u, __ATOMIC_RELAXED, __HIP_MEMORY_SCOPE_AGENT);
+        if (wid == 0) { unsigned polls = 0;
+            while ((unsigned)__builtin_amdgcn_readfirstlane(__hip_atomic_load(cnt + 64 * u.pm, __ATOMIC_RELAXED, __HIP_MEMORY_SCOPE_AGENT)) < 64u) { __builtin_amdgcn_s_sleep(2); if (++polls > (1u << 22)) break; }
+            __builtin_amdgcn_fence(__ATOMIC_ACQUIRE, "agent"); }
+        asm volatile("s_waitcnt vmcnt(0) lgkmcnt(0)" ::: "memory"); __builtin_amdgcn_s_barrier(); asm volatile("" ::: "memory");
+        if (lane < 32) { const float* sl = xbuf + (size_t)(u.pm * BM + row) * 8; float tot = 0.f;
+#pragma unroll
+            for (int t = 0; t < 8; ++t) tot += __hip_atomic_load(sl + t, __ATOMIC_RELAXED, __HIP_MEMORY_SCOPE_AGENT);
+            S[row] = 1.0f / sqrtf(tot * (1.0f / 2048.0f) + eps); }
+        asm volatile("s_waitcnt vmcnt(0) lgkmcnt(0)" ::: "memory"); __builtin_amdgcn_s_barrier(); asm volatile("" ::: "memory");
+    }
+};
+struct EpiResNormBf16 {
+    static constexpr bool PERM = false, AFTER_DRAIN = true, HAS_INIT = true;
+    const float* base; float* out; bf16_t* xn; const float* gain; int ldc; float* part; RowStats st;
+    __device__ __forceinline__ void init(f32x4 (&acc)[2][2][4][2], const Unit& u, int wr, int wc, int fr, int fq) const {
+        const bool piece = (u.mode == 3); const int col0 = u.pn * BM + wc * 32 + 4 * fq;
+#pragma unroll
+        for (int ai = 0; ai < 2; ++ai)
+#pragma unroll
+            for (int m = 0; m < 4; ++m) { const size_t off = (size_t)(u.pm * BM + ai * HALF + wr * 64 + m * 16 + fr) * ldc + col0;
+#pragma unroll
+                for (int bj = 0; bj < 2; ++bj)
+#pragma unroll
+                    for (int n = 0; n < 2; ++n) { f32x4 v = (f32x4){0.f, 0.f, 0.f, 0.f}; if (!piece) v = *(const f32x4*)(base + off + bj * HALF + n * 16); acc[ai][bj][m][n] = v; } }
+    }
+    __device__ __forceinline__ void partial(const f32x4 (&acc)[2][2][4][2], const Unit& u, int wr, int wc, int fr, int fq) const {
+        float* pp = part + ((size_t)u.slot * HALF + wr * 64 + fr) * ldc + u.pn * BM + wc * 32 + 4 * fq;
+#pragma unroll
+        for (int m = 0; m < 4; ++m)
+#pragma unroll
+            for (int bj = 0; bj < 2; ++bj)
+#pragma unroll
+                for (int n = 0; n < 2; ++n) *(f32x4*)(pp + (size_t)(m * 16) * ldc + bj * HALF + n * 16) = acc[0][bj][m][n];
+    }
+    __device__ __forceinline__ void fused(f32x4 (&acc)[2][2][4][2], const Unit& u, int wr, int wc, int fr, int fq, PG8_LAS unsigned char* lds, int wid, int lane) const {
+        const PG8_LAS float* S = (const PG8_LAS float*)(lds + 4096);
+        const int col0 = u.pn * BM + wc * 32 + 4 * fq;
+#pragma unroll
+        for (int ai = 0; ai < 2; ++ai)
+#pragma unroll
+            for (int m = 0; m < 4; ++m) { const size_t off = (size_t)(u.pm * BM + ai * HALF + wr * 64 + m * 16 + fr) * ldc + col0;
+#pragma unroll
+                for (int bj = 0; bj < 2; ++bj)
+#pragma unroll
+                    for (int n = 0; n < 2; ++n) *(f32x4*)(out + off + bj * HALF + n * 16) = acc[ai][bj][m][n]; }
+        st.run(acc, u, wr, wc, fr, fq, lds, wid, lane);
+        f32x4 gv[2][2];
+#pragma unroll
+        for (int bj = 0; bj < 2; ++bj)
+#pragma unroll
+            for (int n = 0; n < 2; ++n) gv[bj][n] = *(const f32x4*)(gain + col0 + bj * HALF + n * 16);
+#pragma unroll
+        for (int ai = 0; ai < 2; ++ai)
+#pragma unroll
+            for (int m = 0; m < 4; ++m) { const int r = ai * HALF + wr * 64 + m * 16 + fr; const float rs = S[r]; const size_t off = (size_t)(u.pm * BM + r) * ldc + col0;
+#pragma unroll
+                for (int bj = 0; bj < 2; ++bj)
+#pragma unroll
+                    for (int n = 0; n < 2; ++n) { const f32x4 o = acc[ai][bj][m][n] * rs * gv[bj][n]; u32x2v w; w.x = cvt_pk_bf16(o[0], o[1]); w.y = cvt_pk_bf16(o[2], o[3]); *(u32x2v*)(xn + off + bj * HALF + n * 16) = w; } }
+    }
+};
+struct EpiResNormF32 {
+    static constexpr bool PERM = false, AFTER_DRAIN = true, HAS_INIT = true;
+    float* out; const float* gain; int ldc; float* part; RowStats st;
+    __device__ __forceinline__ void init(f32x4 (&acc)[2][2][4][2], const Unit& u, int wr, int wc, int fr, int fq) const {
+        const bool piece = (u.mode == 3); const int col0 = u.pn * BM + wc * 32 + 4 * fq;
+#pragma unroll
+        for (int ai = 0; ai < 2; ++ai)
+#pragma unroll
+            for (int m = 0; m < 4; ++m) { const size_t off = (size_t)(u.pm * BM + ai * HALF + wr * 64 + m * 16 + fr) * ldc + col0;
+#pragma unroll
+                for (int bj = 0; bj < 2; ++bj)
+#pragma unroll
+                    for (int n = 0; n < 2; ++n) { f32x4 v = (f32x4){0.f, 0.f, 0.f, 0.f}; if (!piece) v = *(const f32x4*)(out + off + bj * HALF + n * 16); acc[ai][bj][m][n] = v; } }
+    }
+    __device__ __forceinline__ void partial(const f32x4 (&acc)[2][2][4][2], const Unit& u, int wr, int wc, int fr, int fq) const {
+        float* pp = part + ((size_t)u.slot * HALF + wr * 64 + fr) * ldc + u.pn * BM + wc * 32 + 4 * fq;
+#pragma unroll
+        for (int m = 0; m < 4; ++m)
+#pragma unroll
+            for (int bj = 0; bj < 2; ++bj)
+#pragma unroll
+                for (int n = 0; n < 2; ++n) *(f32x4*)(pp + (size_t)(m * 16) * ldc + bj * HALF + n * 16) = acc[0][bj][m][n];
+    }
+    __device__ __forceinline__ void fused(f32x4 (&acc)[2][2][4][2], const Unit& u, int wr, int wc, int fr, int fq, PG8_LAS unsigned char* lds, int wid, int lane) const {
+        const PG8_LAS float* S = (const PG8_LAS float*)(lds + 4096);
+        const int col0 = u.pn * BM + wc * 32 + 4 * fq;
+        st.run(acc, u, wr, wc, fr, fq, lds, wid, lane);
+        f32x4 gv[2][2];
+#pragma unroll
+        for (int bj = 0; bj < 2; ++bj)
+#pragma unroll
+            for (int n = 0; n < 2; ++n) gv[bj][n] = *(const f32x4*)(gain + col0 + bj * HALF + n * 16);
+#pragma unroll
+        for (int ai = 0; ai < 2; ++ai)
+#pragma unroll
+            for (int m = 0; m < 4; ++m) { const int r = ai * HALF + wr * 64 + m * 16 + fr; const float rs = S[r]; const size_t off = (size_t)(u.pm * BM + r) * ldc + col0;
+#pragma unroll
+                for (int bj = 0; bj < 2; ++bj)
+#pragma unroll
+                    for (int n = 0; n < 2; ++n) *(f32x4*)(out + off + bj * HALF + n * 16) = acc[ai][bj][m][n] * rs * gv[bj][n]; }
     }
 };
 #ifndef SKT_PUB
@@ -147,6 +273,7 @@
     if (!S.next(0, cur)) return;
     if constexpr (!Sched::SK) { cur.k0 = 0; cur.nk = nt; cur.mode = 0; cur.slot = 0; }
     f32x4 acc[2][2][4][2];
+    if constexpr (Epi::HAS_INIT) E.init(acc, cur, wr, wc, fr, fq); else {
 #pragma unroll
     for (int a = 0; a < 2; ++a)
 #pragma unroll
@@ -155,6 +282,7 @@
             for (int m = 0; m < 4; ++m)
 #pragma unroll
                 for (int n = 0; n < 2; ++n) acc[a][b][m][n] = (f32x4){0.f, 0.f, 0.f, 0.f};
+    }
     bf16x8 At[4][2], B0[2][2], B1[2][2];
     const char* cA = (const char*)g.A + (size_t)cur.pm * tstep + (size_t)cur.k0 * kstep; const char* cB = (const char*)g.Bt + (size_t)cur.pn * tstep + (size_t)cur.k0 * kstep;
     S.a_ready(cur);
@@ -215,7 +343,9 @@
             if constexpr (Sched::SK) { if (cur.mode == 3) E.partial(acc, cur, wr, wc, fr, fq); else E(acc, cur, wr, wc, fr, fq); }
             else E(acc, cur, wr, wc, fr, fq);
             S.done(cur); }
+        else { if constexpr (Sched::SK) { if (has_next) E.partial(acc, cur, wr, wc, fr, fq); } }
         if (!has_next) break;
+        if constexpr (Epi::HAS_INIT) E.init(acc, nxt, wr, wc, fr, fq); else {
 #pragma unroll
         for (int a = 0; a < 2; ++a)
 #pragma unroll
@@ -224,6 +354,7 @@
                 for (int m = 0; m < 4; ++m)
 #pragma unroll
                     for (int n = 0; n < 2; ++n) acc[a][b][m][n] = (f32x4){0.f, 0.f, 0.f, 0.f};
+        }
         cur = nxt; cA = nA; cB = nB; ++ui;
         if constexpr (ALIGN_EPI) { if (wr == 1) PG8_BAR; }
     }
@@ -255,6 +386,7 @@
                  O_CS = O_GS + (size_t)MS * NH * HK * HV, O_END = O_CS + (size_t)MS * 30 * DC_;
 constexpr size_t MiB = 1u << 20;
 constexpr size_t WS_CTL = 0, CTL_ZERO_BYTES = 1 * MiB;
+constexpr size_t WS_XB2 = 1 * MiB, WS_XB4 = 1 * MiB + 512 * 1024;
 constexpr size_t WS_W1 = 2 * MiB;
 constexpr size_t WS_W2 = 23 * MiB;
 constexpr size_t WS_W3 = 31 * MiB;
@@ -267,7 +399,7 @@
 constexpr size_t WS_END = 250 * MiB;
 static_assert(WS_Z + (size_t)MPAD * N1P * 2 <= WS_MIX && WS_HID + (size_t)MPAD * DFF * 2 <= WS_END && WS_W1 + (size_t)N1P * DM * 2 <= WS_W2 && WS_W3 + (size_t)2 * DFF * DM * 2 <= WS_W4 && WS_W4 + (size_t)DM * DFF * 2 <= WS_H, "d_ws map");
 constexpr size_t DO_O32 = 0, DO_AM = 32 * MiB, DO_DC = 36 * MiB;
-constexpr int CW_TMO = 0, CW_BAR = 4096, CW_SK2 = 16384, CW_SK4 = 16384 + 264 * 64;
+constexpr int CW_TMO = 0, CW_BAR = 4096, CW_RB2 = 16384, CW_SP2 = CW_RB2 + 64 * 40, CW_RB4 = CW_RB2 + 64 * 64, CW_SP4 = CW_RB4 + 64 * 40;
 constexpr size_t WS_SK2 = WS_Z, WS_SK4 = WS_W1;
 static_assert((size_t)32 * 128 * DM * 4 <= WS_MIX - WS_Z && WS_SK4 + (size_t)44 * 128 * DM * 4 <= WS_W4, "K-split slabs");
 constexpr int RING_OFF = 0, RING_BYTES = 131072;
@@ -362,7 +494,7 @@
     }
     __syncthreads();
 }
-struct Args { const float* in[18]; float* out; unsigned char* ws; int ph_lo, ph_hi; };
+struct Args { const float* in[18]; float* out; unsigned char* ws; int ph_lo, ph_hi, pad, pad2; };
 #define P_xp (A.in[0])
 #define P_xs (A.in[1])
 #define P_sgla (A.in[2])
@@ -415,12 +547,18 @@
     if (MAP == 3) { const int t = n >> 8, r = n & 255; return r < 128 ? 128 * t + r : DFF + 128 * t + (r - 128); }
     return n;
 }
-template <int MAP> __device__ __forceinline__ void p0_transpose_item(const float* W, int K, int Nsrc, int Ndst, bf16* WT, LAS float* scr, int item, int lane) {
+template <int MAP> __device__ __forceinline__ void tr_load(float (&tv)[32], const float* W, int Nsrc, int Ndst, int item, int lane) {
     const int nblk = Ndst / 32, kb = item / nblk, nb = item % nblk, k0 = 64 * kb, n0 = 32 * nb;
     const int sc = srccol<MAP>(n0 + (lane & 31));
     const float* src = W + (size_t)k0 * Nsrc + (sc >= 0 ? sc : 0);
-#pragma unroll 8
-    for (int i = 0; i < 32; ++i) { const int kk = 2 * i + (lane >> 5); const float v = src[(size_t)kk * Nsrc]; scr[kk * 33 + (lane & 31)] = sc >= 0 ? v : 0.f; }
+#pragma unroll
+    for (int i = 0; i < 32; ++i) { const int kk = 2 * i + (lane >> 5); tv[i] = src[(size_t)kk * Nsrc]; }
+}
+template <int MAP> __device__ __forceinline__ void tr_store(const float (&tv)[32], int K, int Ndst, bf16* WT, LAS float* scr, int item, int lane) {
+    const int nblk = Ndst / 32, kb = item / nblk, nb = item % nblk, k0 = 64 * kb, n0 = 32 * nb;
+    const int sc = srccol<MAP>(n0 + (lane & 31));
+#pragma unroll
+    for (int i = 0; i < 32; ++i) { const int kk = 2 * i + (lane >> 5); scr[kk * 33 + (lane & 31)] = sc >= 0 ? tv[i] : 0.f; }
     LDS_WAIT(); asm volatile("" ::: "memory");
     const int c = lane & 7;
 #pragma unroll
@@ -429,6 +567,20 @@
         *(GAS v4u*)(WT + (size_t)(n0 + n) * K + k0 + 8 * c) = o; }
     LDS_WAIT(); asm volatile("" ::: "memory");
 }
+template <int MAP> __device__ __forceinline__ void transpose_items(const float* W, int K, int Nsrc, int Ndst, bf16* WT, LAS float* scr, int it0, int stride, int nitems, int lane) {
+    float ta[32], tb[32];
+    int it = it0;
+    if (it < nitems) tr_load<MAP>(ta, W, Nsrc, Ndst, it, lane);
+#pragma unroll 1
+    while (it < nitems) {
+        const int i2 = it + stride; if (i2 < nitems) tr_load<MAP>(tb, W, Nsrc, Ndst, i2, lane);
+        tr_store<MAP>(ta, K, Ndst, WT, scr, it, lane);
+        if (i2 >= nitems) break;
+        const int i3 = i2 + stride; if (i3 < nitems) tr_load<MAP>(ta, W, Nsrc, Ndst, i3, lane);
+        tr_store<MAP>(tb, K, Ndst, WT, scr, i2, lane);
+        it = i3;
+    }
+}
 __device__ __forceinline__ void rms_row_to_bf16(const float* xrow, const float* gain, bf16* orow, int lane, const float* part = nullptr, int ns = 0, size_t pstride = 0, float* xout = nullptr) {
     const GAS f32x4* xr = (const GAS f32x4*)xrow + lane; const GAS f32x4* gr = (const GAS f32x4*)gain + lane;
     f32x4 v[8]; float s = 0.f;
@@ -468,6 +620,16 @@
     const float rstd = 1.0f / sqrtf(wave_sum(s) * (1.f / DM) + RMS_EPS);
 #pragma unroll
     for (int j = 0; j < 8; ++j) { const f32x4 g = gr[64 * j]; xr[64 * j] = v[j] * rstd * g; }
+}
+__device__ __forceinline__ void wg_publish(gu32* w0, gu32* w1, int tid) {
+    if (tid == 0) { __builtin_amdgcn_fence(__ATOMIC_RELEASE, "agent"); asm volatile("s_waitcnt vmcnt(0)" ::: "memory");
+        __hip_atomic_fetch_add(w0, 1u, RLX_AGENT); if (w1) __hip_atomic_fetch_add(w1, 1u, RLX_AGENT); }
+}
+__device__ __forceinline__ void wg_wait_ge(gu32* w, unsigned want, int tid) {
+    if (tid < 64) { unsigned polls = 0;
+        while ((unsigned)__builtin_amdgcn_readfirstlane(__hip_atomic_load(w, RLX_AGENT)) < want) { __builtin_amdgcn_s_sleep(2); if (++polls > (1u << 22)) break; }
+        __builtin_amdgcn_fence(__ATOMIC_ACQUIRE, "agent"); asm volatile("s_waitcnt vmcnt(0)" ::: "memory"); }
+    asm volatile("" ::: "memory"); __syncthreads(); asm volatile("" ::: "memory");
 }
 template <int NS> __device__ __forceinline__ void sample_row_unit(const float* base, const float* part, size_t pstride, const float* gain, float* xout, bf16* obf, float* of32, LAS float* red, int wave, int lane) {
     const int col = 256 * wave + 4 * lane;
@@ -493,23 +655,26 @@
 __device__ __forceinline__ void p0_prologue(Frame& F, const Args& A) {
     LAS float* scr = (LAS float*)(F.lds + RING_OFF + F.wave * 16384);
     const int gw = F.vcu * NWAVES + F.wave, NGW = F.G * NWAVES;
-    constexpr int I_1 = (DM / 64) * (N1P / 32), I_2 = (DM / 64) * (DM / 32), I_3 = (DM / 64) * (2 * DFF / 32), I_4 = (DFF / 64) * (DM / 32);
-    constexpr int NITEMS = I_1 + I_2 + I_3 + I_4;
-    for (int it = gw; it < NITEMS; it += NGW) {
-        int r = it;
-        if (r < I_1) { p0_transpose_item<1>(P_w_in, DM, N1, N1P, P_W1t, scr, r, F.lane); continue; } r -= I_1;
-        if (r < I_2) { p0_transpose_item<0>(P_w_out, DM, DM, DM, P_W2t, scr, r, F.lane); continue; } r -= I_2;
-        if (r < I_3) { p0_transpose_item<3>(P_w_ffn_in, DM, 2 * DFF, 2 * DFF, P_W3t, scr, r, F.lane); continue; } r -= I_3;
-        p0_transpose_item<0>(P_w_ffn_out, DFF, DM, DM, P_W4t, scr, r, F.lane);
-    }
-    for (int m = gw; m < MPAD; m += NGW) {
+    constexpr int I_1 = (DM / 64) * (N1P / 32), I_2 = (DM / 64) * (DM / 32);
+    transpose_items<1>(P_w_in, DM, N1, N1P, P_W1t, scr, gw, NGW, I_1, F.lane);
+    transpose_items<0>(P_w_out, DM, DM, DM, P_W2t, scr, NGW - 1 - gw, NGW, I_2, F.lane);
+    for (int m = NGW - 1 - gw; m < MPAD; m += NGW) {
         if (m < MR) rms_row_to_bf16(m < MP ? P_xp + (size_t)m * DM : P_xs + (size_t)(m - MP) * DM, P_norm_mix, P_H + (size_t)m * DM, F.lane);
         else { GAS v4u* o = (GAS v4u*)(P_H + (size_t)m * DM) + F.lane;
 #pragma unroll
             for (int j = 0; j < 4; ++j) o[64 * j] = (v4u){0u, 0u, 0u, 0u}; }
     }
 }
-
+__device__ __forceinline__ void convert_w3(Frame& F, const Args& A, int wg, int nwgs) {
+    LAS float* scr = (LAS float*)(F.lds + RING_OFF + F.wave * 16384);
+    constexpr int I_3 = (DM / 64) * (2 * DFF / 32);
+    transpose_items<3>(P_w_ffn_in, DM, 2 * DFF, 2 * DFF, P_W3t, scr, wg * NWAVES + F.wave, nwgs * NWAVES, I_3, F.lane);
+}
+__device__ __forceinline__ void convert_w4(Frame& F, const Args& A, int wg, int nwgs) {
+    LAS float* scr = (LAS float*)(F.lds + RING_OFF + F.wave * 16384);
+    constexpr int I_4 = (DFF / 64) * (DM / 32);
+    transpose_items<0>(P_w_ffn_out, DFF, DM, DM, P_W4t, scr, wg * NWAVES + F.wave, nwgs * NWAVES, I_4, F.lane);
+}
 __device__ __forceinline__ void gla_prep_unit(Frame& F, const Args& A, int bh, int c) {
     const int tid = F.tid, b = bh >> 2, h = bh & 3, row0 = b * SEQ + c * CH;
     LAS float* GL = (LAS float*)(F.lds + RING_OFF);
@@ -776,6 +941,10 @@
     v2u o; o.x = pk2(o4.x * rstd * gn.x * silu_f(bflo(go.x)), o4.y * rstd * gn.y * silu_f(bfhi(go.x))); o.y = pk2(o4.z * rstd * gn.z * silu_f(bflo(go.y)), o4.w * rstd * gn.w * silu_f(bfhi(go.y)));
     *(GAS v2u*)(P_MIX + (size_t)row * DM + h * HV + n4) = o;
 }
+constexpr int G1_WGS = 231, G3_WGS = 242;
+#ifndef FUSE_ROWS
+#define FUSE_ROWS 1
+#endif
 constexpr int NKP2 = 2, NKP4 = 4;
 
 #ifdef EXTRA_PHASE
@@ -820,9 +989,11 @@
     if (IN(0)) for (int rep_ = 0; rep_ < REPS(0); ++rep_) { p0_prologue(F, A); }
     SEAM(0);
     if (IN(1)) for (int rep_ = 0; rep_ < REPS(1); ++rep_) {
-        pg8::Gemm g{P_H, P_W1t, MPAD, N1P, DM}; pg8::StaticOrder S; S.init(MPAD, N1P, F.G, (int)blockIdx.x);
-        pg8::EpiStoreBf16 E{P_Z, N1P};
-        pg8::gemm_phase<pg8::EpiStoreBf16, pg8::StaticOrder, true, true>(F.lds + RING_OFF, g, S, E);
+        const int geff = (F.G == 256) ? G1_WGS : F.G;
+        if ((int)blockIdx.x < geff) { pg8::Gemm g{P_H, P_W1t, MPAD, N1P, DM}; pg8::StaticOrder S; S.init(MPAD, N1P, geff, (int)blockIdx.x);
+            pg8::EpiStoreBf16 E{P_Z, N1P};
+            pg8::gemm_phase<pg8::EpiStoreBf16, pg8::StaticOrder, true, true>(F.lds + RING_OFF, g, S, E); }
+        if (geff == F.G) convert_w3(F, A, (int)blockIdx.x, F.G); else if ((int)blockIdx.x >= geff) convert_w3(F, A, (int)blockIdx.x - geff, F.G - geff);
     }
     SEAM(1);
     if (IN(2)) for (int rep_ = 0; rep_ < REPS(2); ++rep_) {
@@ -840,33 +1011,33 @@
     SEAM(3);
     if (IN(4)) for (int rep_ = 0; rep_ < REPS(4); ++rep_) { for (int it = gw; it < MP * NH; it += NGW) gla_onorm_item(F, A, it >> 2, it & 3); }
     SEAM(4);
-    if (IN(5)) for (int rep_ = 0; rep_ < REPS(5); ++rep_) {
-        pg8::Gemm g{P_MIX, P_W2t, MPAD, DM, DM}; pg8::TailSplitOrder S; S.init_ts(MP, DM, DM, F.G, (int)blockIdx.x, NKP2);
-        pg8::EpiResF32 E{P_xp, P_xs, P_out, DM, MP, MP, (float*)(A.ws + WS_SK2)};
-        pg8::gemm_phase<pg8::EpiResF32, pg8::TailSplitOrder, true, true>(F.lds + RING_OFF, g, S, E);
+    if (IN(5)) {
+        pg8::Gemm g{P_MIX, P_W2t, MPAD, DM, DM}; pg8::TailSplitOrder S; S.init_ts(MP, DM, DM, F.G, (int)blockIdx.x, NKP2, true);
+        pg8::RowStats st{(float*)(A.ws + WS_XB2), (unsigned*)(F.ctl + CW_RB2), RMS_EPS};
+        pg8::EpiResNormBf16 E{P_xp, P_out, P_H, P_norm_ffn, DM, (float*)(A.ws + WS_SK2), st};
+        pg8::gemm_phase<pg8::EpiResNormBf16, pg8::TailSplitOrder, false, true>(F.lds + RING_OFF, g, S, E);
+        if ((int)blockIdx.x < S.npieces) wg_publish(F.ctl + CW_SP2, nullptr, F.tid);
+        if ((int)blockIdx.x >= F.G - MS) { wg_wait_ge(F.ctl + CW_SP2, (unsigned)S.npieces, F.tid); const int r = (int)blockIdx.x - (F.G - MS);
+            sample_row_unit<(DM / 64) / NKP2>(P_xs + (size_t)r * DM, (const float*)(A.ws + WS_SK2) + (size_t)r * DM, (size_t)128 * DM, P_norm_ffn, P_out + (size_t)(MP + r) * DM, P_H + (size_t)(MP + r) * DM, nullptr, (LAS float*)(F.lds + RING_OFF), F.wave, F.lane); }
     }
     SEAM(5);
-    if (IN(6)) for (int rep_ = 0; rep_ < REPS(6); ++rep_) {
-        for (int r = F.vcu; r < MS; r += F.G)
-            sample_row_unit<(DM / 64) / NKP2>(P_xs + (size_t)r * DM, (const float*)(A.ws + WS_SK2) + (size_t)r * DM, (size_t)128 * DM, P_norm_ffn, P_out + (size_t)(MP + r) * DM, P_H + (size_t)(MP + r) * DM, nullptr, (LAS float*)(F.lds + RING_OFF), F.wave, F.lane);
-        for (int m = NGW - 1 - gw; m < MP; m += NGW) rms_row_to_bf16(P_out + (size_t)m * DM, P_norm_ffn, P_H + (size_t)m * DM, F.lane); }
-    SEAM(6);
     if (IN(7)) for (int rep_ = 0; rep_ < REPS(7); ++rep_) {
-        pg8::Gemm g{P_H, P_W3t, MPAD, 2 * DFF, DM}; pg8::StaticOrder S; S.init(MPAD, 2 * DFF, F.G, (int)blockIdx.x);
-        pg8::EpiSwiglu E{P_HID, DFF};
-        pg8::gemm_phase<pg8::EpiSwiglu, pg8::StaticOrder, true, true>(F.lds + RING_OFF, g, S, E);
+        const int geff = (F.G == 256) ? G3_WGS : F.G;
+        if ((int)blockIdx.x < geff) { pg8::Gemm g{P_H, P_W3t, MPAD, 2 * DFF, DM}; pg8::StaticOrder S; S.init(MPAD, 2 * DFF, geff, (int)blockIdx.x);
+            pg8::EpiSwiglu E{P_HID, DFF};
+            pg8::gemm_phase<pg8::EpiSwiglu, pg8::StaticOrder, true, true>(F.lds + RING_OFF, g, S, E); }
+        if (geff == F.G) convert_w4(F, A, (int)blockIdx.x, F.G); else if ((int)blockIdx.x >= geff) convert_w4(F, A, (int)blockIdx.x - geff, F.G - geff);
     }
     SEAM(7);
-    if (IN(8)) for (int rep_ = 0; rep_ < REPS(8); ++rep_) {
-        pg8::Gemm g{P_HID, P_W4t, MPAD, DM, DFF}; pg8::TailSplitOrder S; S.init_ts(MP, DM, DFF, F.G, (int)blockIdx.x, NKP4);
-        pg8::EpiResF32 E{P_out, P_out, P_out, DM, MP, MP, (float*)(A.ws + WS_SK4)};
-        pg8::gemm_phase<pg8::EpiResF32, pg8::TailSplitOrder, true, true>(F.lds + RING_OFF, g, S, E);
-    }
-    SEAM(8);
-    if (IN(9)) for (int rep_ = 0; rep_ < REPS(9); ++rep_) {
-        for (int r = F.vcu; r < MS; r += F.G)
-            sample_row_unit<(DFF / 64) / NKP4>(P_out + (size_t)(MP + r) * DM, (const float*)(A.ws + WS_SK4) + (size_t)r * DM, (size_t)128 * DM, P_norm_final, nullptr, nullptr, P_out + (size_t)(MP + r) * DM, (LAS float*)(F.lds + RING_OFF), F.wave, F.lane);
-        for (int m = NGW - 1 - gw; m < MP; m += NGW) rms_row_inplace(P_out + (size_t)m * DM, P_norm_final, F.lane); }
+    if (IN(8)) {
+        pg8::Gemm g{P_HID, P_W4t, MPAD, DM, DFF}; pg8::TailSplitOrder S; S.init_ts(MP, DM, DFF, F.G, (int)blockIdx.x, NKP4, true);
+        pg8::RowStats st{(float*)(A.ws + WS_XB4), (unsigned*)(F.ctl + CW_RB4), RMS_EPS};
+        pg8::EpiResNormF32 E{P_out, P_norm_final, DM, (float*)(A.ws + WS_SK4), st};
+        pg8::gemm_phase<pg8::EpiResNormF32, pg8::TailSplitOrder, false, true>(F.lds + RING_OFF, g, S, E);
+        if ((int)blockIdx.x < S.npieces) wg_publish(F.ctl + CW_SP4, nullptr, F.tid);
+        if ((int)blockIdx.x >= F.G - MS) { wg_wait_ge(F.ctl + CW_SP4, (unsigned)S.npieces, F.tid); const int r = (int)blockIdx.x - (F.G - MS);
+            sample_row_unit<(DFF / 64) / NKP4>(P_out + (size_t)(MP + r) * DM, (const float*)(A.ws + WS_SK4) + (size_t)r * DM, (size_t)128 * DM, P_norm_final, nullptr, nullptr, P_out + (size_t)(MP + r) * DM, (LAS float*)(F.lds + RING_OFF), F.wave, F.lane); }
+    }
 #undef IN
 #undef SEAM
 }
@@ -885,7 +1056,7 @@
         grid = cus;
     }
     if (grid < 0) return;
-    if (N_LAUNCHES == 1) { if (hipMemsetAsync((char*)d_ws + WS_CTL, 0, CTL_ZERO_BYTES, stream) != hipSuccess) return; }
+    if (hipMemsetAsync((char*)d_ws + WS_CTL, 0, CTL_ZERO_BYTES, stream) != hipSuccess) return;
     Args a{};
     for (int i = 0; i < 18; ++i) a.in[i] = (const float*)d_in[i];
     a.out = (float*)d_out; a.ws = (unsigned char*)d_ws;
@@ -895,7 +1066,7 @@
         const hipError_t le = hipPeekAtLastError();
         if (le != hipSuccess) { fprintf(stderr, "kernel_launch: launch %d failed: %s\n", li, hipGetErrorName(le)); break; }
 #ifdef EXTRA_PHASE
-        if (N_LAUNCHES != 1 && li == EXTRA_PHASE) hipLaunchKernelGGL(hymba_fwd, dim3(grid), dim3(NWAVES * 64), LDS_BYTES, stream, a);
+        if (N_LAUNCHES != 1 && li == EXTRA_PHASE) { Args a2 = a; a2.pad = 1; hipLaunchKernelGGL(hymba_fwd, dim3(grid), dim3(NWAVES * 64), LDS_BYTES, stream, a2); }
 #endif
     }
 }
```

Result: faster. 996.4 us (-2.2%).
